# Performance work log

Hardware: AMD Instinct MI355X
Metric: run time of the kernel (lower is better)

## Reference

```python
"""Bidirectional hybrid encoder trunk: DEPTH layers, each a gated parallel-mixer block followed by a squared-ReLU MLP.

Each layer: h = RMSNorm(x); one combined input projection h @ w_in whose columns are partitioned among
  A) bidirectional multi-scale retention (4 heads, rotary q/k, fixed per-head decay gamma^|n-m|, chunkwise-recurrent form,
     per-head GroupNorm, swish gate),
  B) bidirectional S5 diagonal SSM (16 groups x 16 channels, one 64-dim complex diagonal state per group, ZOH,
     associative scan per direction with separate Lambda/dt/B/C, Re(C x) + D u, GELU, GLU projection),
  C) bidirectional gated linear attention (4 heads, low-rank data-dependent key-wise forget gate, chunked form,
     per-head RMSNorm, swish output gate).
Each branch is projected to D_MODEL, merged with per-channel sigmoid gates computed from h, then one output projection;
then x += SqReLU-MLP(RMSNorm(x)). A final RMSNorm is applied.
Input x: (BATCH, SEQ, D_MODEL) float32. Output: (BATCH, SEQ, D_MODEL).
"""
import math
import jax, jax.numpy as jnp
from jax import lax
import numpy as np

D_MODEL = 1024
BATCH = 16
SEQ = 4096
DEPTH = 4

RET_HEADS = 4
RET_DK = 64
RET_DV = 64
RET_CHUNK = 128
RET_W = RET_HEADS * RET_DV
ROPE_BASE = 10000.0

S5_WIDTH = 256
S5_GROUP = 16
S5_GROUPS = S5_WIDTH // S5_GROUP
S5_STATE = 64
DT_MIN = 1e-3
DT_MAX = 1e-1

GLA_HEADS = 4
GLA_DK = 64
GLA_DV = 128
GLA_RANK = 16
GLA_TAU = 16.0
GLA_CHUNK = 64
GLA_KW = GLA_HEADS * GLA_DK
GLA_VW = GLA_HEADS * GLA_DV

N_BRANCH = 3
D_FF = 4 * D_MODEL
EPS = 1e-6

IN_SPLITS = (RET_HEADS * RET_DK, RET_HEADS * RET_DK, RET_W, RET_W, S5_WIDTH,
             GLA_KW, GLA_KW, GLA_VW, GLA_RANK, GLA_VW)
D_IN = 4 * RET_W + S5_WIDTH + 2 * GLA_KW + 2 * GLA_VW + GLA_RANK


def rmsnorm(x, g):
    xf = x.astype(jnp.float32)
    y = xf * lax.rsqrt(jnp.mean(xf * xf, axis=-1, keepdims=True) + EPS)
    return (y * g.astype(jnp.float32)).astype(x.dtype)


def head_norm(o, g, center, dtype):
    if center:
        o = o - jnp.mean(o, axis=-1, keepdims=True)
    o = o * lax.rsqrt(jnp.mean(o * o, axis=-1, keepdims=True) + EPS)
    Bn, L = o.shape[0], o.shape[1]
    return (o.reshape(Bn, L, -1) * g.astype(jnp.float32)).astype(dtype)


def rotary(x, pos):
    d = x.shape[-1]
    inv = 1.0 / (ROPE_BASE ** (jnp.arange(0, d, 2, dtype=jnp.float32) / d))
    ang = pos.astype(jnp.float32)[:, None] * inv[None, :]
    cos = jnp.cos(ang)[None, :, None, :]
    sin = jnp.sin(ang)[None, :, None, :]
    xf = x.astype(jnp.float32)
    x1, x2 = xf[..., : d // 2], xf[..., d // 2:]
    return jnp.concatenate([x1 * cos - x2 * sin, x1 * sin + x2 * cos], axis=-1)


def _retention_state_scan(kv, dec, reverse):
    def step(S, kv_n):
        return dec[None, :, None, None] * S + kv_n, S
    _, prev = lax.scan(step, jnp.zeros_like(kv[:, 0]), jnp.moveaxis(kv, 1, 0), reverse=reverse)
    return jnp.moveaxis(prev, 0, 1)


def retention_bidir(q, k, v):
    Bn, L, H, dk = q.shape
    dv = v.shape[-1]
    C = RET_CHUNK
    N = L // C
    f32 = jnp.float32
    q = q.astype(f32).reshape(Bn, N, C, H, dk) * (dk ** -0.5)
    k = k.astype(f32).reshape(Bn, N, C, H, dk)
    v = v.astype(f32).reshape(Bn, N, C, H, dv)
    log_g = jnp.log1p(-jnp.exp2(-5.0 - jnp.arange(H, dtype=f32)))
    idx = jnp.arange(C, dtype=f32)
    dmat = jnp.exp(log_g[:, None, None] * jnp.abs(idx[:, None] - idx[None, :]))
    s = jnp.einsum('bnihd,bnjhd->bnhij', q, k) * dmat
    o = jnp.einsum('bnhij,bnjhe->bnihe', s, v)
    w_f = jnp.exp(log_g[None, :] * (C - 1.0 - idx)[:, None])
    w_b = jnp.exp(log_g[None, :] * idx[:, None])
    kv_f = jnp.einsum('bnjhd,jh,bnjhe->bnhde', k, w_f, v)
    kv_b = jnp.einsum('bnjhd,jh,bnjhe->bnhde', k, w_b, v)
    dec = jnp.exp(log_g * C)
    S_f = _retention_state_scan(kv_f, dec, False)
    S_b = _retention_state_scan(kv_b, dec, True)
    q_f = jnp.exp(log_g[None, :] * (idx + 1.0)[:, None])
    q_b = jnp.exp(log_g[None, :] * (C - idx)[:, None])
    o = (o + jnp.einsum('bnihd,bnhde->bnihe', q * q_f[:, :, None], S_f)
           + jnp.einsum('bnihd,bnhde->bnihe', q * q_b[:, :, None], S_b))
    return o.reshape(Bn, L, H, dv)


def gla_chunked(q, k, v, log_a, strict):
    Bn, L, H, dk = q.shape
    dv = v.shape[-1]
    C = GLA_CHUNK
    N = L // C
    f32 = jnp.float32
    q = q.astype(f32).reshape(Bn, N, C, H, dk)
    k = k.astype(f32).reshape(Bn, N, C, H, dk)
    v = v.astype(f32).reshape(Bn, N, C, H, dv)
    b = jnp.cumsum(log_a.astype(f32).reshape(Bn, N, C, H, dk), axis=2)
    b_last = b[:, :, -1]
    q_in = q * jnp.exp(b)
    k_in = k * jnp.exp(-b)
    s = jnp.einsum('bnihd,bnjhd->bnhij', q_in, k_in)
    mask = jnp.tril(jnp.ones((C, C), dtype=bool), k=-1 if strict else 0)
    s = jnp.where(mask, s, 0.0)
    o = jnp.einsum('bnhij,bnjhe->bnihe', s, v)
    k_st = k * jnp.exp(b_last[:, :, None] - b)
    kv = jnp.einsum('bnjhd,bnjhe->bnhde', k_st, v)

    def step(S, inp):
        kv_n, dec_n = inp
        return dec_n[..., None] * S + kv_n, S

    _, S_prev = lax.scan(step, jnp.zeros_like(kv[:, 0]),
                         (jnp.moveaxis(kv, 1, 0), jnp.moveaxis(jnp.exp(b_last), 1, 0)))
    o = o + jnp.einsum('bnihd,bnhde->bnihe', q_in, jnp.moveaxis(S_prev, 0, 1))
    return o.reshape(Bn, L, H, dv)


def _lin_rec(e_i, e_j):
    a_i, b_i = e_i
    a_j, b_j = e_j
    return a_j * a_i, a_j * b_i + b_j


def s5_direction(u, lam_re, lam_im, log_dt, b_re, b_im, c_re, c_im, reverse):
    f32 = jnp.float32
    L = u.shape[1]
    lam = lax.complex(lam_re.astype(f32), lam_im.astype(f32))
    dt = jnp.exp(log_dt.astype(f32))[:, None]
    lam_bar = jnp.exp(lam * dt)
    Bm = lax.complex(b_re.astype(f32), b_im.astype(f32))
    B_bar = ((lam_bar - 1.0) / lam)[..., None] * Bm
    Bu = jnp.einsum('blgc,gpc->blgp', u.astype(jnp.complex64), B_bar)
    a = jnp.broadcast_to(lam_bar[None, None], (1, L) + lam_bar.shape)
    _, xs = lax.associative_scan(_lin_rec, (a, Bu), axis=1, reverse=reverse)
    Cm = lax.complex(c_re.astype(f32), c_im.astype(f32))
    return jnp.real(jnp.einsum('blgp,gcp->blgc', xs, Cm))


def setup_inputs(seed: int = 0) -> dict:
    key = jax.random.key(seed)
    ks = jax.random.split(key, 32)
    f32 = jnp.float32

    def nrm(k, shape, scale):
        return jax.random.normal(k, shape, f32) * scale

    G, P, Hc = S5_GROUPS, S5_STATE, S5_GROUP
    lam_im_base = (math.pi * jnp.arange(P, dtype=f32))[None, None, None, :]
    return {
        "x": nrm(ks[0], (BATCH, SEQ, D_MODEL), 1.0),
        "norm1_g": 1.0 + nrm(ks[1], (DEPTH, D_MODEL), 0.02),
        "w_in": nrm(ks[2], (DEPTH, D_MODEL, D_IN), D_MODEL ** -0.5),
        "ret_norm_g": 1.0 + nrm(ks[3], (DEPTH, RET_W), 0.02),
        "s5_lam_re": -0.5 + nrm(ks[4], (DEPTH, 2, G, P), 0.01),
        "s5_lam_im": lam_im_base + nrm(ks[5], (DEPTH, 2, G, P), 0.01),
        "s5_log_dt": jax.random.uniform(ks[6], (DEPTH, 2, G), f32, math.log(DT_MIN), math.log(DT_MAX)),
        "s5_b_re": nrm(ks[7], (DEPTH, 2, G, P, Hc), (2 * Hc) ** -0.5),
        "s5_b_im": nrm(ks[8], (DEPTH, 2, G, P, Hc), (2 * Hc) ** -0.5),
        "s5_c_re": nrm(ks[9], (DEPTH, 2, G, Hc, P), (2 * P) ** -0.5 * 4.0),
        "s5_c_im": nrm(ks[10], (DEPTH, 2, G, Hc, P), (2 * P) ** -0.5 * 4.0),
        "s5_d": nrm(ks[11], (DEPTH, S5_WIDTH), 1.0),
        "gla_w_gate": nrm(ks[12], (DEPTH, 2, GLA_RANK, GLA_KW), GLA_RANK ** -0.5),
        "gla_b_gate": nrm(ks[13], (DEPTH, 2, GLA_KW), 0.1),
        "gla_norm_g": 1.0 + nrm(ks[14], (DEPTH, GLA_VW), 0.02),
        "w_branch_a": nrm(ks[15], (DEPTH, RET_W, D_MODEL), RET_W ** -0.5),
        "w_branch_b": nrm(ks[16], (DEPTH, S5_WIDTH, 2 * D_MODEL), S5_WIDTH ** -0.5),
        "w_branch_c": nrm(ks[17], (DEPTH, GLA_VW, D_MODEL), GLA_VW ** -0.5),
        "w_merge_gate": nrm(ks[18], (DEPTH, D_MODEL, N_BRANCH * D_MODEL), D_MODEL ** -0.5),
        "b_merge_gate": nrm(ks[19], (DEPTH, N_BRANCH * D_MODEL), 0.1),
        "w_out": nrm(ks[20], (DEPTH, D_MODEL, D_MODEL), D_MODEL ** -0.5),
        "norm2_g": 1.0 + nrm(ks[21], (DEPTH, D_MODEL), 0.02),
        "w_ff1": nrm(ks[22], (DEPTH, D_MODEL, D_FF), D_MODEL ** -0.5),
        "w_ff2": nrm(ks[23], (DEPTH, D_FF, D_MODEL), D_FF ** -0.5),
        "final_norm_g": 1.0 + nrm(ks[24], (D_MODEL,), 0.02),
    }


def reference(x, norm1_g, w_in, ret_norm_g, s5_lam_re, s5_lam_im, s5_log_dt, s5_b_re, s5_b_im,
              s5_c_re, s5_c_im, s5_d, gla_w_gate, gla_b_gate, gla_norm_g, w_branch_a, w_branch_b,
              w_branch_c, w_merge_gate, b_merge_gate, w_out, norm2_g, w_ff1, w_ff2, final_norm_g):
    Bn, L, D = x.shape
    dt = x.dtype
    pos = jnp.arange(L)
    split_idx = [int(s) for s in np.cumsum(IN_SPLITS)[:-1]]
    for l in range(DEPTH):
        h = rmsnorm(x, norm1_g[l])
        z = h @ w_in[l]
        a_q, a_k, a_v, a_g, b_u, c_q, c_k, c_v, c_lr, c_r = jnp.split(z, split_idx, axis=-1)

        rq = rotary(a_q.reshape(Bn, L, RET_HEADS, RET_DK), pos)
        rk = rotary(a_k.reshape(Bn, L, RET_HEADS, RET_DK), pos)
        ro = retention_bidir(rq, rk, a_v.reshape(Bn, L, RET_HEADS, RET_DV))
        ro = head_norm(ro, ret_norm_g[l], True, dt) * jax.nn.silu(a_g)
        br_a = ro @ w_branch_a[l]

        u = b_u.astype(jnp.float32).reshape(Bn, L, S5_GROUPS, S5_GROUP)
        y = (s5_direction(u, s5_lam_re[l, 0], s5_lam_im[l, 0], s5_log_dt[l, 0], s5_b_re[l, 0],
                          s5_b_im[l, 0], s5_c_re[l, 0], s5_c_im[l, 0], False)
             + s5_direction(u, s5_lam_re[l, 1], s5_lam_im[l, 1], s5_log_dt[l, 1], s5_b_re[l, 1],
                            s5_b_im[l, 1], s5_c_re[l, 1], s5_c_im[l, 1], True)
             + s5_d[l].astype(jnp.float32).reshape(S5_GROUPS, S5_GROUP) * u)
        y = jax.nn.gelu(y.reshape(Bn, L, S5_WIDTH), approximate=False).astype(dt)
        glu = y @ w_branch_b[l]
        br_b = glu[..., :D] * jax.nn.sigmoid(glu[..., D:])

        gq = c_q.reshape(Bn, L, GLA_HEADS, GLA_DK) * (GLA_DK ** -0.5)
        gk = c_k.reshape(Bn, L, GLA_HEADS, GLA_DK)
        gv = c_v.reshape(Bn, L, GLA_HEADS, GLA_DV)
        lr = c_lr.astype(jnp.float32)
        la_f = (jax.nn.log_sigmoid(lr @ gla_w_gate[l, 0].astype(jnp.float32)
                                   + gla_b_gate[l, 0].astype(jnp.float32)) / GLA_TAU
                ).reshape(Bn, L, GLA_HEADS, GLA_DK)
        la_b = (jax.nn.log_sigmoid(lr @ gla_w_gate[l, 1].astype(jnp.float32)
                                   + gla_b_gate[l, 1].astype(jnp.float32)) / GLA_TAU
                ).reshape(Bn, L, GLA_HEADS, GLA_DK)
        go_f = gla_chunked(gq, gk, gv, la_f, False)
        go_b = jnp.flip(gla_chunked(jnp.flip(gq, 1), jnp.flip(gk, 1), jnp.flip(gv, 1),
                                    jnp.flip(la_b, 1), True), 1)
        go = head_norm(go_f + go_b, gla_norm_g[l], False, dt) * jax.nn.silu(c_r)
        br_c = go @ w_branch_c[l]

        gates = jax.nn.sigmoid(h @ w_merge_gate[l] + b_merge_gate[l])
        g_a, g_b, g_c = jnp.split(gates, N_BRANCH, axis=-1)
        x = x + (g_a * br_a + g_b * br_b + g_c * br_c) @ w_out[l]

        h2 = rmsnorm(x, norm2_g[l])
        x = x + jnp.square(jax.nn.relu(h2 @ w_ff1[l])) @ w_ff2[l]
    return rmsnorm(x, final_norm_g)
```

## Files before the change

kernel.hip:

```cpp
#include <hip/hip_runtime.h>
#include <hip/hip_cooperative_groups.h>
#include <cstdio>
#include <cstdint>
namespace cg = cooperative_groups;

#define LAS __attribute__((address_space(3)))
typedef unsigned short bf16_t;
typedef short bf16x8 __attribute__((ext_vector_type(8)));
typedef float f32x4 __attribute__((ext_vector_type(4)));
typedef float f32x2 __attribute__((ext_vector_type(2)));
typedef unsigned u32x4 __attribute__((ext_vector_type(4)));
typedef unsigned u32x2 __attribute__((ext_vector_type(2)));

#ifndef EN_A
#define EN_A 1
#endif
#ifndef EN_B
#define EN_B 1
#endif
#ifndef EN_C
#define EN_C 1
#endif

constexpr int NTOK = 65536, DM = 1024, SEQ = 4096, DEPTH = 4, DFF = 4096;
constexpr int ZS = 3072;
constexpr int C_RQ = 0, C_RK = 256, C_RV = 512, C_RG = 768, C_SU = 1024, C_GQ = 1280, C_GK = 1536, C_GV = 1792, C_GR = 2304, C_LR = 2816;
constexpr int LDS_BYTES = 131072 + 16;
constexpr size_t ZR_OFF = 0, ZG_OFF = (size_t)65536 * 1024, ZL_OFF = ZG_OFF + (size_t)65536 * 1536;
constexpr float EPS = 1e-6f;

constexpr size_t WS_WZ = 0;
constexpr size_t WS_WG = WS_WZ + 6291456;
constexpr size_t WS_WA = WS_WG + 6291456;
constexpr size_t WS_WB = WS_WA + 524288;
constexpr size_t WS_WC = WS_WB + 1048576;
constexpr size_t WS_WO = WS_WC + 1048576;
constexpr size_t WS_W1 = WS_WO + 2097152;
constexpr size_t WS_W2 = WS_W1 + 8388608;
constexpr size_t WS_T1 = WS_W2 + 8388608;
constexpr size_t WS_T2 = WS_T1 + 8388608;
constexpr size_t WS_UC = WS_T2 + 41943040;
constexpr size_t WS_XL = WS_UC + 41943040;
constexpr size_t WS_H  = WS_XL + 16777216;
constexpr size_t WS_Z  = WS_H + 134217728;
constexpr size_t WS_RO = WS_Z + 402653184;
constexpr size_t WS_Y  = WS_RO + 33554432;
constexpr size_t WS_GO = WS_Y + 33554432;
constexpr size_t WS_GST = WS_GO + 67108864;
constexpr size_t WS_RST = WS_GST + 134217728;
constexpr size_t WS_GDEC = WS_RST + 67108864;
constexpr size_t WS_CTL = WS_GDEC + 2097152;
constexpr size_t WS_END = WS_CTL + 16384;

struct Params { const float* in[25]; float* out; unsigned char* ws; };
struct S5In { const float *lam_re, *lam_im, *log_dt, *b_re, *b_im, *c_re, *c_im, *d; };

__device__ __forceinline__ float bf2f(unsigned b) { return __uint_as_float(b << 16); }
typedef __bf16 bf16v2_t __attribute__((ext_vector_type(2)));
__device__ __forceinline__ unsigned pk2(float lo, float hi) { const f32x2 v = {lo, hi}; const bf16v2_t b = __builtin_convertvector(v, bf16v2_t); return __builtin_bit_cast(unsigned, b); }
__device__ __forceinline__ unsigned f2bf(float f) { return pk2(f, f) & 0xffffu; }

__device__ __forceinline__ float sigmoidf_(float x) { return __builtin_amdgcn_rcpf(1.0f + __expf(-x)); }
__device__ __forceinline__ void sincos_turns(double turns, float& s, float& c) { turns -= rint(turns); const float t = (float)turns; s = __builtin_amdgcn_sinf(t); c = __builtin_amdgcn_cosf(t); }
__device__ __forceinline__ int ltid(int wv) { int lane; asm volatile("v_mbcnt_lo_u32_b32 %0, -1, 0\n\tv_mbcnt_hi_u32_b32 %0, -1, %0" : "=v"(lane)); return wv * 64 + lane; }
__device__ __forceinline__ int lbid() { int t = blockIdx.x; asm volatile("" : "+s"(t)); return t; }
__device__ __forceinline__ int lgdim() { int t = gridDim.x; asm volatile("" : "+s"(t)); return t; }
__device__ __forceinline__ float shx(float v, int mask, int lane) { return __int_as_float(__builtin_amdgcn_ds_bpermute((lane ^ mask) << 2, __float_as_int(v))); }
constexpr double INV2PI = 0.15915494309189533577;
__device__ __forceinline__ f32x2 gelu_pk(f32x2 v) {
    const f32x2 av = __builtin_elementwise_abs(v), d = av * 0.2316418882f + 1.0f;
    f32x2 t; t.x = __builtin_amdgcn_rcpf(d.x); t.y = __builtin_amdgcn_rcpf(d.y);
    f32x2 q = t * 0.5307027145f + (-0.7265760135f); q = q * t + 0.7107068705f; q = q * t + (-0.142248368f); q = q * t + 0.127414796f; q = q * t;
    const f32x2 s = (v * v) * (-0.72134752044f);
    f32x2 e; e.x = __builtin_amdgcn_exp2f(s.x); e.y = __builtin_amdgcn_exp2f(s.y);
    const f32x2 m = v * (q * e), r = v - m;
    f32x2 o; o.x = v.x < 0.f ? m.x : r.x; o.y = v.y < 0.f ? m.y : r.y; return o;
}

namespace pg8 {
constexpr int BM = 256, BK = 64, HALF = 128, HTB = HALF * BK * 2, STAGE_BYTES = 8 * HTB, NXCD = 8, WGM = 8;
__device__ __forceinline__ int lds_byte(int r, int c) { const int st = (r >> 4) * 2 + (c >> 5), rr = r & 15, cc = c & 31, ob = rr * 64 + cc * 2; return st * 1024 + (ob ^ (((ob >> 9) & 1) << 5)); }
__device__ __forceinline__ void stage_rc(int b, int& R, int& C) { const int st = b / 1024, sb = b % 1024, swz = sb ^ (((sb >> 9) & 1) << 5); R = (st >> 1) * 16 + swz / 64; C = (st & 1) * 32 + (swz % 64) / 2; }
__device__ __forceinline__ int perm32(int rho) { const int n = rho >> 4, i = rho & 15; return 8 * (i >> 2) + 4 * n + (i & 3); }

struct Unit { int pm, pn, bt; };

__device__ __forceinline__ void remap(int L, int nM, int nN, int& pm, int& pn) {
    const int nwg = nM * nN; int wgid = L;
    { const int q = nwg / NXCD, r = nwg % NXCD, xcd = wgid % NXCD, off = wgid / NXCD; wgid = (xcd < r ? xcd * (q + 1) : r * (q + 1) + (xcd - r) * q) + off; }
    const int nig = WGM * nN, gid = wgid / nig, fm = gid * WGM, gsz = (nM - fm) < WGM ? (nM - fm) : WGM;
    pm = fm + ((wgid % nig) % gsz); pn = (wgid % nig) / gsz;
}
struct OrderStd {
    const char* A; const char* Bt; int nM, nN, G, c; size_t tA, tB;
    __device__ __forceinline__ void init(const void* A_, int lda, const void* Bt_, int ldb, int M, int N) { A = (const char*)A_; Bt = (const char*)Bt_; nM = M / BM; nN = N / BM; G = lgdim(); c = lbid(); tA = (size_t)BM * lda * 2; tB = (size_t)BM * ldb * 2; }
    __device__ __forceinline__ bool next(int i, Unit& u) const { const long L = (long)i * G + c; if (L >= (long)nM * nN) return false; remap((int)L, nM, nN, u.pm, u.pn); u.bt = 0; return true; }
    __device__ __forceinline__ const char* a_ptr(const Unit& u) const { return A + (size_t)u.pm * tA; }
    __device__ __forceinline__ const char* b_ptr(const Unit& u) const { return Bt + (size_t)u.pn * tB; }
};
struct OrderMerge {
    const char* A; const char* Bt; int nM, G, c; size_t tA, tB;
    __device__ __forceinline__ void init(const void* A_, int lda, const void* Bt_, int ldb, int M) { A = (const char*)A_; Bt = (const char*)Bt_; nM = M / BM; G = lgdim(); c = lbid(); tA = (size_t)BM * lda * 2; tB = (size_t)BM * ldb * 2; }
    __device__ __forceinline__ bool next(int i, Unit& u) const { const int sup = i / 3, seg = i - sup * 3; const long L = (long)sup * G + c; if (L >= (long)nM * 4) return false; int j; remap((int)L, nM, 4, u.pm, j); u.pn = seg * 4 + j; u.bt = 0; return true; }
    __device__ __forceinline__ const char* a_ptr(const Unit& u) const { return A + (size_t)u.pm * tA; }
    __device__ __forceinline__ const char* b_ptr(const Unit& u) const { return Bt + (size_t)u.pn * tB; }
};
struct OrderBatch {
    const char* A; const char* Bt; int nM, nN, G, c; size_t tA, tB, gA, gB;
    __device__ __forceinline__ void init(const void* A_, int lda, size_t gA_, const void* Bt_, int ldb, size_t gB_, int nM_, int nN_) { A = (const char*)A_; Bt = (const char*)Bt_; nM = nM_; nN = nN_; G = lgdim(); c = lbid(); tA = (size_t)BM * lda * 2; tB = (size_t)BM * ldb * 2; gA = gA_; gB = gB_; }
    __device__ __forceinline__ bool next(int i, Unit& u) const {
        const long L = (long)i * G + c; const int per = nM * nN; if (L >= 16L * per) return false;
        const int x = (int)(L & 7), r = (int)(L >> 3), npx = 2 * per;
        const int g = 2 * x + r / per, t = r % per; (void)npx;
        u.bt = g; u.pm = t / nN; u.pn = t % nN; return true; }
    __device__ __forceinline__ const char* a_ptr(const Unit& u) const { return A + (size_t)u.bt * gA + (size_t)u.pm * tA; }
    __device__ __forceinline__ const char* b_ptr(const Unit& u) const { return Bt + (size_t)u.bt * gB + (size_t)u.pn * tB; }
};

template <bool ALIGN_EPI = true, bool SP2 = true, class Epi, class Sched>
__device__ __forceinline__ void gemm_phase(LAS unsigned char* lds, const Sched& S, const Epi& E, const int K, const int lda, const int ldb, const int wv) {
    int tid_ = ltid(wv);
    const int tid = tid_, wid = __builtin_amdgcn_readfirstlane(tid >> 6), lane = tid & 63, wr = wid >> 2, wc = wid & 3, fr = lane & 15, fq = lane >> 4;
    const int nt = K / BK;
    unsigned voffA[2], voffB[2];
#pragma unroll
    for (int i = 0; i < 2; ++i) { int R, C; stage_rc(tid * 16 + i * 8192, R, C); const int Rb = Epi::PERM ? ((R & ~31) + perm32(R & 31)) : R;
        voffA[i] = (unsigned)(R * lda + C) * 2u; voffB[i] = (unsigned)(Rb * ldb + C) * 2u; }
    const size_t kstep = (size_t)(BK * 2);
    const size_t hstepA = (size_t)HALF * lda * 2, hstepB = (size_t)HALF * ldb * 2;
    const unsigned ldsw = (unsigned)wid * 1024u;
    const int aoff = lds_byte(wr * 64 + fr, fq * 8), boff = lds_byte(wc * 32 + fr, fq * 8);
#define PG8_SA(b, h) (((b) * 2 + (h)) * HTB)
#define PG8_SB(b, h) ((4 + (b) * 2 + (h)) * HTB)
#define PG8_STAGE(bufoff, gbase, voff) do { _Pragma("unroll") for (int _i = 0; _i < 2; ++_i) \
        __builtin_amdgcn_global_load_lds((const unsigned*)((const char*)(gbase) + (voff)[_i]), (LAS unsigned*)(lds + (bufoff) + ldsw + _i * 8192), 16, 0, 0); } while (0)
#define PG8_LDA(dst, b, h) do { _Pragma("unroll") for (int m = 0; m < 4; ++m) _Pragma("unroll") for (int k = 0; k < 2; ++k) dst[m][k] = *(const LAS bf16x8*)(lds + PG8_SA(b, h) + aoff + m * 2048 + k * 1024); } while (0)
#define PG8_LDB(dst, b, h) do { _Pragma("unroll") for (int n = 0; n < 2; ++n) _Pragma("unroll") for (int k = 0; k < 2; ++k) dst[n][k] = *(const LAS bf16x8*)(lds + PG8_SB(b, h) + boff + n * 2048 + k * 1024); } while (0)
#define PG8_MMA(ai, bj, At, Bt) do { __builtin_amdgcn_s_setprio(1); _Pragma("unroll") for (int m = 0; m < 4; ++m) _Pragma("unroll") for (int n = 0; n < 2; ++n) _Pragma("unroll") for (int k = 0; k < 2; ++k) \
        acc[ai][bj][m][n] = __builtin_amdgcn_mfma_f32_16x16x32_bf16(Bt[n][k], At[m][k], acc[ai][bj][m][n], 0, 0, 0); __builtin_amdgcn_s_setprio(0); } while (0)
#define PG8_WAIT_V(n) asm volatile("s_waitcnt vmcnt(" #n ")" ::: "memory")
#define PG8_WAIT_L(n) asm volatile("s_waitcnt lgkmcnt(" #n ")" ::: "memory")
#define PG8_BAR __builtin_amdgcn_s_barrier()
#define PG8_SCHED __builtin_amdgcn_sched_barrier(0)
    Unit cur, nxt; int ui = 0;
    if (!S.next(0, cur)) return;
    f32x4 acc[2][2][4][2];
#pragma unroll
    for (int a = 0; a < 2; ++a)
#pragma unroll
        for (int b = 0; b < 2; ++b)
#pragma unroll
            for (int m = 0; m < 4; ++m)
#pragma unroll
                for (int n = 0; n < 2; ++n) acc[a][b][m][n] = (f32x4){0.f, 0.f, 0.f, 0.f};
    bf16x8 At[4][2], B0[2][2], B1[2][2];
    const char* cA = S.a_ptr(cur); const char* cB = S.b_ptr(cur);
    if constexpr (SP2) {
        PG8_STAGE(PG8_SB(0, 0), cB, voffB); PG8_STAGE(PG8_SB(0, 1), cB + hstepB, voffB); PG8_STAGE(PG8_SA(0, 0), cA, voffA); PG8_STAGE(PG8_SA(0, 1), cA + hstepA, voffA);
        if (wr == 1) PG8_BAR;
        PG8_WAIT_V(2); PG8_BAR;
        PG8_STAGE(PG8_SB(1, 0), cB + kstep, voffB); PG8_STAGE(PG8_SA(1, 0), cA + kstep, voffA); PG8_STAGE(PG8_SB(1, 1), cB + hstepB + kstep, voffB);
        PG8_WAIT_V(6); PG8_BAR;
    } else {
    PG8_STAGE(PG8_SB(0, 0), cB, voffB); PG8_STAGE(PG8_SA(0, 0), cA, voffA); PG8_STAGE(PG8_SB(0, 1), cB + hstepB, voffB); PG8_STAGE(PG8_SA(0, 1), cA + hstepA, voffA);
    if (wr == 1) PG8_BAR;
    PG8_WAIT_V(4); PG8_BAR;
    PG8_STAGE(PG8_SB(1, 0), cB + kstep, voffB); PG8_STAGE(PG8_SA(1, 0), cA + kstep, voffA); PG8_STAGE(PG8_SB(1, 1), cB + hstepB + kstep, voffB);
    PG8_WAIT_V(6); PG8_BAR;
    }
    for (;;) {
        const bool has_next = S.next(ui + 1, nxt);
        const char* nA = has_next ? S.a_ptr(nxt) : cA; const char* nB = has_next ? S.b_ptr(nxt) : cB;
        for (int t = 0; t < nt; t += 2) {
            const bool last = (t == nt - 2);
            const char* a1 = cA + (size_t)(t + 1) * kstep;
            const char* a2 = last ? nA : cA + (size_t)(t + 2) * kstep; const char* b2 = last ? nB : cB + (size_t)(t + 2) * kstep;
            const char* a3 = a2 + kstep; const char* b3 = b2 + kstep;
            if constexpr (SP2) {
            PG8_LDB(B0, 0, 0); PG8_LDB(B1, 0, 1); PG8_SCHED; PG8_LDA(At, 0, 0); PG8_STAGE(PG8_SA(1, 1), a1 + hstepA, voffA);
            PG8_WAIT_V(8); PG8_WAIT_L(0); PG8_BAR; PG8_MMA(0, 0, At, B0); PG8_MMA(0, 1, At, B1); PG8_BAR; PG8_SCHED;
            PG8_LDA(At, 0, 1); PG8_STAGE(PG8_SB(0, 0), b2, voffB); PG8_STAGE(PG8_SB(0, 1), b2 + hstepB, voffB); PG8_STAGE(PG8_SA(0, 0), a2, voffA);
            PG8_WAIT_V(8); PG8_WAIT_L(0); PG8_BAR; PG8_MMA(1, 0, At, B0); PG8_MMA(1, 1, At, B1); PG8_BAR; PG8_SCHED;
            PG8_LDB(B0, 1, 0); PG8_LDB(B1, 1, 1); PG8_SCHED; PG8_LDA(At, 1, 0); PG8_STAGE(PG8_SA(0, 1), a2 + hstepA, voffA);
            PG8_WAIT_V(8); PG8_WAIT_L(0); PG8_BAR; PG8_MMA(0, 0, At, B0); PG8_MMA(0, 1, At, B1); PG8_BAR; PG8_SCHED;
            PG8_LDA(At, 1, 1); PG8_STAGE(PG8_SB(1, 0), b3, voffB); PG8_STAGE(PG8_SB(1, 1), b3 + hstepB, voffB); PG8_STAGE(PG8_SA(1, 0), a3, voffA);
            PG8_WAIT_V(8); PG8_WAIT_L(0); PG8_BAR; PG8_MMA(1, 0, At, B0); PG8_MMA(1, 1, At, B1); PG8_BAR; PG8_SCHED;
            } else {
            PG8_LDB(B0, 0, 0); PG8_SCHED; PG8_LDA(At, 0, 0); PG8_STAGE(PG8_SA(1, 1), a1 + hstepA, voffA);
            PG8_WAIT_L(8); PG8_BAR; PG8_WAIT_L(0); PG8_MMA(0, 0, At, B0); PG8_BAR; PG8_SCHED;
            PG8_LDB(B1, 0, 1); PG8_STAGE(PG8_SB(0, 0), b2, voffB);
            PG8_BAR; PG8_WAIT_L(0); PG8_MMA(0, 1, At, B1); PG8_BAR;
            PG8_LDA(At, 0, 1); PG8_STAGE(PG8_SA(0, 0), a2, voffA);
            PG8_BAR; PG8_WAIT_L(0); PG8_MMA(1, 0, At, B0); PG8_BAR; PG8_SCHED;
            PG8_STAGE(PG8_SB(0, 1), b2 + hstepB, voffB);
            PG8_WAIT_V(6); PG8_BAR; PG8_MMA(1, 1, At, B1); PG8_BAR;
            PG8_LDB(B0, 1, 0); PG8_SCHED; PG8_LDA(At, 1, 0); PG8_STAGE(PG8_SA(0, 1), a2 + hstepA, voffA);
            PG8_WAIT_L(8); PG8_BAR; PG8_WAIT_L(0); PG8_MMA(0, 0, At, B0); PG8_BAR; PG8_SCHED;
            PG8_LDB(B1, 1, 1); PG8_STAGE(PG8_SB(1, 0), b3, voffB);
            PG8_BAR; PG8_WAIT_L(0); PG8_MMA(0, 1, At, B1); PG8_BAR;
            PG8_LDA(At, 1, 1); PG8_STAGE(PG8_SA(1, 0), a3, voffA);
            PG8_BAR; PG8_WAIT_L(0); PG8_MMA(1, 0, At, B0); PG8_BAR; PG8_SCHED;
            PG8_STAGE(PG8_SB(1, 1), b3 + hstepB, voffB);
            PG8_WAIT_V(6); PG8_BAR; PG8_MMA(1, 1, At, B1); PG8_BAR;
            }
        }
        if constexpr (ALIGN_EPI) { if (wr == 0) PG8_BAR; }
        { const int l2 = ltid(wv) & 63; E(acc, cur, wr, wc, l2 & 15, l2 >> 4); }
        if (!has_next) break;
#pragma unroll
        for (int a = 0; a < 2; ++a)
#pragma unroll
            for (int b = 0; b < 2; ++b)
#pragma unroll
                for (int m = 0; m < 4; ++m)
#pragma unroll
                    for (int n = 0; n < 2; ++n) acc[a][b][m][n] = (f32x4){0.f, 0.f, 0.f, 0.f};
        cur = nxt; cA = nA; cB = nB; ++ui;
        if constexpr (ALIGN_EPI) { if (wr == 1) PG8_BAR; }
    }
    PG8_WAIT_V(0);
    if constexpr (!ALIGN_EPI) { if (wr == 0) PG8_BAR; }
    PG8_BAR;
#undef PG8_SA
#undef PG8_SB
#undef PG8_STAGE
#undef PG8_LDA
#undef PG8_LDB
#undef PG8_MMA
#undef PG8_WAIT_V
#undef PG8_WAIT_L
#undef PG8_BAR
#undef PG8_SCHED
}

typedef const f32x4 (&AccRef)[2][2][4][2];

struct EpiZ {
    static constexpr bool PERM = true; bf16_t* z; bf16_t* uc;
    __device__ __forceinline__ void operator()(AccRef acc, const Unit& u, int wr, int wc, int fr, int fq) const {
        const int row0 = u.pm * BM + wr * 64 + fr;
#pragma unroll
        for (int ai = 0; ai < 2; ++ai)
#pragma unroll
            for (int m = 0; m < 4; ++m) { const int r = row0 + ai * HALF + m * 16;
#pragma unroll
                for (int bj = 0; bj < 2; ++bj) { const f32x4 v0 = acc[ai][bj][m][0], v1 = acc[ai][bj][m][1];
                    u32x4 w; w.x = pk2(v0[0], v0[1]); w.y = pk2(v0[2], v0[3]); w.z = pk2(v1[0], v1[1]); w.w = pk2(v1[2], v1[3]);
                    const int c0 = u.pn * BM + bj * HALF + wc * 32 + 8 * fq;
                    if (u.pn == 4) { const int cc = c0 - C_SU, g = cc >> 4, c8 = cc & 15, b = r >> 12, t = r & 4095;
                        *(u32x4*)(uc + ((size_t)(g * 1024 + b * 64 + (t >> 6)) * 1280 + (t & 63) * 16 + c8)) = w; }
                    else { const int tb = r >> 6, i = r & 63; size_t off;
                        if (c0 < 1024) off = ZR_OFF + ((size_t)(tb * 4 + ((c0 >> 6) & 3)) * 64 + i) * 256 + (c0 >> 8) * 64 + (c0 & 63);
                        else if (c0 < C_GV) off = ZG_OFF + ((size_t)(tb * 4 + (((c0 - C_GQ) >> 6) & 3)) * 64 + i) * 384 + ((c0 - C_GQ) >> 8) * 64 + (c0 & 63);
                        else if (c0 < C_LR) { const int cc = c0 - C_GV, sec = cc >> 9, hh = (cc >> 7) & 3; off = ZG_OFF + ((size_t)(tb * 4 + hh) * 64 + i) * 384 + 128 + sec * 128 + (cc & 127); }
                        else off = ZL_OFF + (size_t)r * 16 + (c0 - C_LR);
                        if (c0 < C_LR + 16) *(u32x4*)(z + off) = w; } } }
    }
};
struct EpiXloc {
    static constexpr bool PERM = false; float* X;
    __device__ __forceinline__ void operator()(AccRef acc, const Unit& u, int wr, int wc, int fr, int fq) const {
        float* base = X + (size_t)u.bt * 1024 * 256; const int row0 = u.pm * BM + wr * 64 + fr, col0 = wc * 32 + 4 * fq;
#pragma unroll
        for (int ai = 0; ai < 2; ++ai)
#pragma unroll
            for (int m = 0; m < 4; ++m) { float* rowp = base + (size_t)(row0 + ai * HALF + m * 16) * 256 + col0;
#pragma unroll
                for (int bj = 0; bj < 2; ++bj)
#pragma unroll
                    for (int n = 0; n < 2; ++n) *(f32x4*)(rowp + bj * HALF + n * 16) = acc[ai][bj][m][n]; }
    }
};
struct EpiS5Y {
    static constexpr bool PERM = true; bf16_t* Y;
    __device__ __forceinline__ void operator()(AccRef acc, const Unit& u, int wr, int wc, int fr, int fq) const {
        const int row0 = u.pm * BM + wr * 64 + fr;
#pragma unroll
        for (int ai = 0; ai < 2; ++ai)
#pragma unroll
            for (int m = 0; m < 4; ++m) { const int r = row0 + ai * HALF + m * 16;
                const int b = r >> 6, n = r & 63;
#pragma unroll
                for (int bj = 0; bj < 2; ++bj) { const f32x4 v0 = acc[ai][bj][m][0], v1 = acc[ai][bj][m][1];
                    const f32x2 a = gelu_pk((f32x2){v0[0], v0[1]}), bb = gelu_pk((f32x2){v0[2], v0[3]}), c = gelu_pk((f32x2){v1[0], v1[1]}), d = gelu_pk((f32x2){v1[2], v1[3]});
                    u32x4 w; w.x = pk2(a.x, a.y); w.y = pk2(bb.x, bb.y); w.z = pk2(c.x, c.y); w.w = pk2(d.x, d.y);
                    const int c0 = u.pn * BM + bj * HALF + wc * 32 + 8 * fq, t = c0 >> 4, c8 = c0 & 15;
                    *(u32x4*)(Y + (size_t)(b * SEQ + n * 64 + t) * 256 + u.bt * 16 + c8) = w; } }
    }
};
template <int ACT  > struct EpiBf16 {
    static constexpr bool PERM = true; bf16_t* O; int ldc;
    __device__ __forceinline__ void operator()(AccRef acc, const Unit& u, int wr, int wc, int fr, int fq) const {
        const int row0 = u.pm * BM + wr * 64 + fr, col0 = u.pn * BM + wc * 32 + 8 * fq;
#pragma unroll
        for (int ai = 0; ai < 2; ++ai)
#pragma unroll
            for (int m = 0; m < 4; ++m) { bf16_t* rowp = O + (size_t)(row0 + ai * HALF + m * 16) * ldc + col0;
#pragma unroll
                for (int bj = 0; bj < 2; ++bj) { f32x4 v0 = acc[ai][bj][m][0], v1 = acc[ai][bj][m][1];
                    if (ACT == 1) {
#pragma unroll
                        for (int j = 0; j < 4; ++j) { const float a = __builtin_amdgcn_fmed3f(v0[j], 0.f, 3.0e38f), b = __builtin_amdgcn_fmed3f(v1[j], 0.f, 3.0e38f); v0[j] = a * a; v1[j] = b * b; } }
                    u32x4 w; w.x = pk2(v0[0], v0[1]); w.y = pk2(v0[2], v0[3]); w.z = pk2(v1[0], v1[1]); w.w = pk2(v1[2], v1[3]);
                    *(u32x4*)(rowp + bj * HALF) = w; } }
    }
};
struct EpiGLU {
    static constexpr bool PERM = true; bf16_t* O;
    __device__ __forceinline__ void operator()(AccRef acc, const Unit& u, int wr, int wc, int fr, int fq) const {
        const int row0 = u.pm * BM + wr * 64 + fr, col0 = u.pn * HALF + wc * 32 + 8 * fq;
#pragma unroll
        for (int ai = 0; ai < 2; ++ai)
#pragma unroll
            for (int m = 0; m < 4; ++m) { bf16_t* rowp = O + (size_t)(row0 + ai * HALF + m * 16) * DM + col0;
                f32x4 v0 = acc[ai][0][m][0], v1 = acc[ai][0][m][1]; const f32x4 g0 = acc[ai][1][m][0], g1 = acc[ai][1][m][1];
#pragma unroll
                for (int j = 0; j < 4; ++j) { v0[j] *= sigmoidf_(g0[j]); v1[j] *= sigmoidf_(g1[j]); }
                u32x4 w; w.x = pk2(v0[0], v0[1]); w.y = pk2(v0[2], v0[3]); w.z = pk2(v1[0], v1[1]); w.w = pk2(v1[2], v1[3]);
                *(u32x4*)rowp = w; }
    }
};
struct EpiMerge {
    static constexpr bool PERM = true; const bf16_t* br; bf16_t* mg; const float* bias;
    __device__ __forceinline__ void operator()(AccRef acc, const Unit& u, int wr, int wc, int fr, int fq) const {
        const int seg = u.pn >> 2, j = u.pn & 3;
        const int row0 = u.pm * BM + wr * 64 + fr, ch0 = j * BM + wc * 32 + 8 * fq;
        const bf16_t* brs = br + (size_t)seg * NTOK * DM;
        f32x4 bv[2][2];
#pragma unroll
        for (int bj = 0; bj < 2; ++bj)
#pragma unroll
            for (int n = 0; n < 2; ++n) bv[bj][n] = *(const f32x4*)(bias + seg * DM + ch0 + bj * HALF + 4 * n);
#pragma unroll
        for (int ai = 0; ai < 2; ++ai)
#pragma unroll
            for (int m = 0; m < 4; ++m) { const size_t ro = (size_t)(row0 + ai * HALF + m * 16) * DM + ch0;
#pragma unroll
                for (int bj = 0; bj < 2; ++bj) { const f32x4 a0 = acc[ai][bj][m][0] + bv[bj][0], a1 = acc[ai][bj][m][1] + bv[bj][1];
                    const u32x4 bw = *(const u32x4*)(brs + ro + bj * HALF);
                    float r[8];
                    r[0] = bf2f(bw.x & 0xffffu) * sigmoidf_(a0[0]); r[1] = bf2f(bw.x >> 16) * sigmoidf_(a0[1]); r[2] = bf2f(bw.y & 0xffffu) * sigmoidf_(a0[2]); r[3] = bf2f(bw.y >> 16) * sigmoidf_(a0[3]);
                    r[4] = bf2f(bw.z & 0xffffu) * sigmoidf_(a1[0]); r[5] = bf2f(bw.z >> 16) * sigmoidf_(a1[1]); r[6] = bf2f(bw.w & 0xffffu) * sigmoidf_(a1[2]); r[7] = bf2f(bw.w >> 16) * sigmoidf_(a1[3]);
                    if (seg != 0) { const u32x4 mw = *(const u32x4*)(mg + ro + bj * HALF);
                        r[0] += bf2f(mw.x & 0xffffu); r[1] += bf2f(mw.x >> 16); r[2] += bf2f(mw.y & 0xffffu); r[3] += bf2f(mw.y >> 16);
                        r[4] += bf2f(mw.z & 0xffffu); r[5] += bf2f(mw.z >> 16); r[6] += bf2f(mw.w & 0xffffu); r[7] += bf2f(mw.w >> 16); }
                    u32x4 w; w.x = pk2(r[0], r[1]); w.y = pk2(r[2], r[3]); w.z = pk2(r[4], r[5]); w.w = pk2(r[6], r[7]);
                    *(u32x4*)(mg + ro + bj * HALF) = w; } }
    }
};
struct EpiRes {
    static constexpr bool PERM = false; static constexpr int PMODE = 0; const float* Xin; float* X;
    __device__ __forceinline__ void operator()(AccRef acc, const Unit& u, int wr, int wc, int fr, int fq) const {
        const int row0 = u.pm * BM + wr * 64 + fr, col0 = u.pn * BM + wc * 32 + 4 * fq;
#pragma unroll
        for (int ai = 0; ai < 2; ++ai)
#pragma unroll
            for (int m = 0; m < 4; ++m) { const size_t ro = (size_t)(row0 + ai * HALF + m * 16) * DM + col0;
#pragma unroll
                for (int bj = 0; bj < 2; ++bj)
#pragma unroll
                    for (int n = 0; n < 2; ++n) { *(f32x4*)(X + ro + bj * HALF + n * 16) = *(const f32x4*)(Xin + ro + bj * HALF + n * 16) + acc[ai][bj][m][n]; } }
    }
};
}

__device__ __forceinline__ float wave_sum(float v, int lane) {
#pragma unroll
    for (int o = 1; o < 64; o <<= 1) v += shx(v, o, lane);
    return v;
}
__device__ __forceinline__ void rmsnorm_phase(const float* xin, float* xcopy, const float* g, bf16_t* h, const int wv) {
    const int tid = ltid(wv), lane = tid & 63, wave = tid >> 6, step = lgdim() * 8;
    f32x4 gv[4];
#pragma unroll
    for (int i = 0; i < 4; ++i) gv[i] = *(const f32x4*)(g + i * 256 + lane * 4);
    int row = lbid() * 8 + wave; f32x4 v[4], nv[4];
    if (row < NTOK) {
#pragma unroll
        for (int i = 0; i < 4; ++i) v[i] = *(const f32x4*)(xin + (size_t)row * DM + i * 256 + lane * 4); }
    for (; row < NTOK; row += step) {
        if (row + step < NTOK) {
#pragma unroll
            for (int i = 0; i < 4; ++i) nv[i] = *(const f32x4*)(xin + (size_t)(row + step) * DM + i * 256 + lane * 4); }
        float s = 0.f;
#pragma unroll
        for (int i = 0; i < 4; ++i) s += v[i][0] * v[i][0] + v[i][1] * v[i][1] + v[i][2] * v[i][2] + v[i][3] * v[i][3];
        s = wave_sum(s, lane); const float rs = __builtin_amdgcn_rsqf(s * (1.0f / DM) + EPS);
#pragma unroll
        for (int i = 0; i < 4; ++i) { u32x2 w; w.x = pk2(v[i][0] * rs * gv[i][0], v[i][1] * rs * gv[i][1]); w.y = pk2(v[i][2] * rs * gv[i][2], v[i][3] * rs * gv[i][3]);
            *(u32x2*)(h + (size_t)row * DM + i * 256 + lane * 4) = w;
            if (xcopy) *(f32x4*)(xcopy + (size_t)row * DM + i * 256 + lane * 4) = v[i]; }
#pragma unroll
        for (int i = 0; i < 4; ++i) v[i] = nv[i];
    }
}
__device__ __forceinline__ void final_norm_phase(float* x, const float* g, const int wv) {
    const int tid = ltid(wv), lane = tid & 63, wave = tid >> 6;
    f32x4 gv[4];
#pragma unroll
    for (int i = 0; i < 4; ++i) gv[i] = *(const f32x4*)(g + i * 256 + lane * 4);
    for (int row = lbid() * 8 + wave; row < NTOK; row += lgdim() * 8) {
        float* xr = x + (size_t)row * DM; f32x4 v[4]; float s = 0.f;
#pragma unroll
        for (int i = 0; i < 4; ++i) { v[i] = *(const f32x4*)(xr + i * 256 + lane * 4); s += v[i][0] * v[i][0] + v[i][1] * v[i][1] + v[i][2] * v[i][2] + v[i][3] * v[i][3]; }
        s = wave_sum(s, lane); const float rs = __builtin_amdgcn_rsqf(s * (1.0f / DM) + EPS);
#pragma unroll
        for (int i = 0; i < 4; ++i) *(f32x4*)(xr + i * 256 + lane * 4) = v[i] * rs * gv[i];
    }
}

template <class Map>
__device__ __forceinline__ void conv_issue(const float* src, int Nsrc, int ntn, int t, int tid, Map map, float (&r)[8]) {
    const int tn = t % ntn, tk = t / ntn;
#pragma unroll
    for (int it = 0; it < 8; ++it) { const int idx = it * 512 + tid, kk = idx >> 6, nn = idx & 63; const int col = map(tn * 64 + nn);
        r[it] = col >= 0 ? src[(size_t)(tk * 64 + kk) * Nsrc + col] : 0.f; }
}
template <class Map>
__device__ __forceinline__ void conv_T(LAS unsigned char* lds, const float* src, int K, int Nsrc, bf16_t* dst, int Ndst, Map map, const int wv) {
    LAS float* tile = (LAS float*)lds;
    const int tid = ltid(wv), ntn = Ndst / 64, ntiles = ntn * (K / 64), G = lgdim();
    float cur[8], nx1[8], nx2[8];
    int t = lbid();
    if (t < ntiles) conv_issue(src, Nsrc, ntn, t, tid, map, cur);
    if (t + G < ntiles) conv_issue(src, Nsrc, ntn, t + G, tid, map, nx1);
    for (; t < ntiles; t += G) {
        if (t + 2 * G < ntiles) conv_issue(src, Nsrc, ntn, t + 2 * G, tid, map, nx2);
        const int tn = t % ntn, tk = t / ntn;
#pragma unroll
        for (int it = 0; it < 8; ++it) { const int idx = it * 512 + tid, kk = idx >> 6, nn = idx & 63; tile[nn * 65 + kk] = cur[it]; }
        asm volatile("s_waitcnt lgkmcnt(0)\n\ts_barrier" ::: "memory");
        { const int nn = tid >> 3, sg = tid & 7; LAS const float* tp = tile + nn * 65 + sg * 8;
          u32x4 w; w.x = pk2(tp[0], tp[1]); w.y = pk2(tp[2], tp[3]); w.z = pk2(tp[4], tp[5]); w.w = pk2(tp[6], tp[7]);
          *(u32x4*)(dst + (size_t)(tn * 64 + nn) * K + tk * 64 + sg * 8) = w; }
        asm volatile("s_waitcnt lgkmcnt(0)\n\ts_barrier" ::: "memory");
#pragma unroll
        for (int it = 0; it < 8; ++it) { cur[it] = nx1[it]; nx1[it] = nx2[it]; }
    }
}
struct MapId { __device__ __forceinline__ int operator()(int n) const { return n; } };
struct MapZ { __device__ __forceinline__ int operator()(int n) const { return n < 2304 ? n : (n < 2816 ? n + 16 : (n < 2832 ? n - 512 : -1)); } };
struct MapGLU { __device__ __forceinline__ int operator()(int n) const { const int pn = n >> 8, bj = (n >> 7) & 1, i = n & 127; return bj * 1024 + pn * 128 + i; } };

__device__ __forceinline__ void s5_prep(LAS unsigned char* lds, const S5In p, int l, int unit, bf16_t* T1t, bf16_t* T2t, const int wv) {
    const int tid = ltid(wv), g = unit >> 4, c = unit & 15;
    LAS f32x2* Lpow = (LAS f32x2*)lds;
    LAS f32x2* Bb = (LAS f32x2*)(lds + 66560);
    LAS f32x2* Wm = (LAS f32x2*)(lds + 66560 + 16384);
    LAS float* Kt = (LAS float*)(lds + 66560 + 32768);
    const float* lam_re = p.lam_re + (size_t)l * 2048; const float* lam_im = p.lam_im + (size_t)l * 2048; const float* log_dt = p.log_dt + (size_t)l * 32;
    const float* b_re = p.b_re + (size_t)l * 32768; const float* b_im = p.b_im + (size_t)l * 32768;
    const float* c_re = p.c_re + (size_t)l * 32768; const float* c_im = p.c_im + (size_t)l * 32768;
    {
        const int dp = tid >> 2, dir = dp >> 6, pp = dp & 63, q4 = tid & 3;
        const float lr = lam_re[(dir * 16 + g) * 64 + pp], li = lam_im[(dir * 16 + g) * 64 + pp], dt = __expf(log_dt[dir * 16 + g]);
        for (int tau = q4; tau <= 64; tau += 4) { const float mag = __expf(lr * dt * (float)tau); float s, cs; sincos_turns((double)li * (double)dt * (double)tau * INV2PI, s, cs);
            Lpow[(dir * 64 + pp) * 65 + tau] = (f32x2){mag * cs, mag * s}; }
        const float mag1 = __expf(lr * dt); float s1, c1; sincos_turns((double)li * (double)dt * INV2PI, s1, c1);
        const float nr = mag1 * c1 - 1.0f, ni = mag1 * s1, den = 1.0f / (lr * lr + li * li);
        const float rr = (nr * lr + ni * li) * den, ri = (ni * lr - nr * li) * den;
#pragma unroll
        for (int e = 0; e < 4; ++e) { const int cp = q4 * 4 + e; const float br = b_re[((dir * 16 + g) * 64 + pp) * 16 + cp], bi = b_im[((dir * 16 + g) * 64 + pp) * 16 + cp];
            Bb[(dir * 64 + pp) * 16 + cp] = (f32x2){rr * br - ri * bi, rr * bi + ri * br}; }
    }
    __syncthreads();
#pragma unroll
    for (int k = 0; k < 4; ++k) { const int idx = tid + 512 * k, dir = idx >> 10, pp = (idx >> 4) & 63;
        const float cr = c_re[((dir * 16 + g) * 16 + c) * 64 + pp], ci = c_im[((dir * 16 + g) * 16 + c) * 64 + pp]; const f32x2 b = Bb[idx];
        Wm[idx] = (f32x2){cr * b.x - ci * b.y, cr * b.y + ci * b.x}; }
    __syncthreads();
#pragma unroll
    for (int k = 0; k < 4; ++k) { const int idx = tid + 512 * k, dir = idx >> 10, tau = (idx >> 4) & 63, cp = idx & 15; float s = 0.f;
        for (int pp = 0; pp < 64; ++pp) { const f32x2 w = Wm[(dir * 64 + pp) * 16 + cp], L = Lpow[(dir * 64 + pp) * 65 + tau]; s += w.x * L.x - w.y * L.y; }
        Kt[idx] = s; }
    __syncthreads();
    const float Dv = p.d[l * 256 + g * 16 + c];
    for (int k = 0; k < 20; ++k) { const int seg = tid + 512 * k, t = seg / 160, sk = seg - t * 160; float v[8];
        if (sk < 128) { const int s = sk >> 1, c0 = (sk & 1) * 8;
#pragma unroll
            for (int e = 0; e < 8; ++e) { const int cp = c0 + e; float a = 0.f; if (t >= s) a += Kt[(t - s) * 16 + cp]; if (s >= t) a += Kt[1024 + (s - t) * 16 + cp]; if (s == t && cp == c) a += Dv; v[e] = a; } }
        else { const int kk = (sk - 128) * 8, which = kk >> 6, p0 = kk & 63, dir = which >> 1, im = which & 1, tau = dir == 0 ? t + 1 : 64 - t;
#pragma unroll
            for (int e = 0; e < 8; ++e) { const int pp = p0 + e; const float cr = c_re[((dir * 16 + g) * 16 + c) * 64 + pp], ci = c_im[((dir * 16 + g) * 16 + c) * 64 + pp]; const f32x2 L = Lpow[(dir * 64 + pp) * 65 + tau];
                v[e] = im ? -(cr * L.y + ci * L.x) : (cr * L.x - ci * L.y); } }
        u32x4 w; w.x = pk2(v[0], v[1]); w.y = pk2(v[2], v[3]); w.z = pk2(v[4], v[5]); w.w = pk2(v[6], v[7]);
        *(u32x4*)(T2t + ((size_t)g * 1024 + t * 16 + c) * 1280 + sk * 8) = w; }
#pragma unroll
    for (int k = 0; k < 4; ++k) { const int seg = tid + 512 * k, rr = seg >> 7, sk = seg & 127, dir = rr >> 3, ri = (rr >> 2) & 1, pp = 4 * c + (rr & 3), s = sk >> 1, c0 = (sk & 1) * 8;
        const f32x2 L = Lpow[(dir * 64 + pp) * 65 + (dir == 0 ? 63 - s : s)]; float v[8];
#pragma unroll
        for (int e = 0; e < 8; ++e) { const f32x2 b = Bb[(dir * 64 + pp) * 16 + c0 + e]; v[e] = ri ? (L.x * b.y + L.y * b.x) : (L.x * b.x - L.y * b.y); }
        u32x4 w; w.x = pk2(v[0], v[1]); w.y = pk2(v[2], v[3]); w.z = pk2(v[4], v[5]); w.w = pk2(v[6], v[7]);
        *(u32x4*)(T1t + ((size_t)g * 256 + dir * 128 + ri * 64 + pp) * 1024 + sk * 8) = w; }
    __syncthreads();
}
constexpr int L_BF = 0, L_BB = 16640, L_QIN = 33280, L_KIN = 42496, L_P = 51712, L_VT = 60928, L_ST = 79360, L_LR = 97792  , L_WG = 102912  ,
              L_BG = 113152  , L_TOT = 113664, L_NG = 117760  ;
constexpr int GS = 40;
constexpr int RS = 72;
template <int DV, bool GATED> struct Bla {
    const bf16_t* z; const bf16_t* zl; const float* wg; const float* bg; bf16_t* st; float* dec; const float* ng; bf16_t* out; int ldo;
};
__device__ __forceinline__ void lds_barrier() { asm volatile("s_waitcnt lgkmcnt(0)\n\ts_barrier" ::: "memory"); }
__device__ __forceinline__ bf16x8 frag(LAS const bf16_t* base, int row0, int kb, int lane) { return *(LAS const bf16x8*)(base + (row0 + (lane & 15)) * RS + kb * 32 + (lane >> 4) * 8); }
__device__ __forceinline__ void unpack4(u32x2 w, float* o) { o[0] = bf2f(w.x & 0xffffu); o[1] = bf2f(w.x >> 16); o[2] = bf2f(w.y & 0xffffu); o[3] = bf2f(w.y >> 16); }

template <int DV, bool GATED, bool S2> struct BlaRegs { u32x2 k0, k1, q0, q1; u32x4 lrf; u32x4 v[DV / 64]; u32x4 st[2][DV / 64]; u32x4 og[DV / 64]; };
template <int DV, bool GATED, bool S2>
__device__ __forceinline__ void bla_issue(const Bla<DV, GATED>& P, int unit, int tid, BlaRegs<DV, GATED, S2>& R) {
    const int b = unit >> 8, n = (unit >> 2) & 63, h = unit & 3, j = tid >> 3, sg = tid & 7; const int tok0 = b * SEQ + n * 64;
    constexpr int ROW = 128 + 2 * DV;
    const bf16_t* zr = P.z + ((size_t)((b * 64 + n) * 4 + h) * 64 + j) * ROW;
    R.k0 = *(const u32x2*)(zr + 64 + sg * 4); R.k1 = *(const u32x2*)(zr + 64 + 32 + sg * 4);
    if (S2) { R.q0 = __builtin_nontemporal_load((const u32x2*)(zr + sg * 4)); R.q1 = __builtin_nontemporal_load((const u32x2*)(zr + 32 + sg * 4)); }
    constexpr int NV = DV / 8;
#pragma unroll
    for (int q = 0; q < NV / 8; ++q) R.v[q] = *(const u32x4*)(zr + 128 + sg * NV + q * 8);
    if (GATED) { const int lane = tid & 63, jt = (tid >> 6) & 3;
        R.lrf = (lane < 32) ? *(const u32x4*)(P.zl + (size_t)(tok0 + jt * 16 + (lane & 15)) * 16 + (lane >> 4) * 8) : (u32x4){0u, 0u, 0u, 0u}; }
    if (S2) {
#pragma unroll
        for (int dir = 0; dir < 2; ++dir) { const bf16_t* stb = P.st + ((size_t)((b * 4 + h) * 2 + dir) * 64 + n) * (DV * 64);
#pragma unroll
            for (int q = 0; q < DV / 64; ++q) { const int sgi = tid + 512 * q, e = sgi >> 3, d8 = (sgi & 7) * 8; R.st[dir][q] = __builtin_nontemporal_load((const u32x4*)(stb + e * 64 + d8)); } }
#pragma unroll
        for (int q = 0; q < NV / 8; ++q) R.og[q] = __builtin_nontemporal_load((const u32x4*)(zr + 128 + DV + sg * NV + q * 8));
    }
}
template <int DV, bool GATED>
__device__ __forceinline__ void bla_head_consts(LAS unsigned char* lds, const Bla<DV, GATED>& P, int h, int tid) {
    LAS bf16_t* wgt = (LAS bf16_t*)(lds + L_WG); LAS bf16_t* lra = (LAS bf16_t*)(lds + L_LR); LAS float* bgs = (LAS float*)(lds + L_BG); LAS float* ngs = (LAS float*)(lds + L_NG);
    if (GATED) {
#pragma unroll
        for (int k = 0; k < 4; ++k) { const int idx = tid + 512 * k, dir = idx >> 10, r = (idx >> 6) & 15, d = idx & 63; wgt[(dir * 64 + d) * GS + r] = (bf16_t)f2bf(P.wg[(dir * 16 + r) * 256 + h * 64 + d]); }
#pragma unroll
        for (int k = 0; k < 4; ++k) { const int idx = tid + 512 * k, c = idx >> 4, r = 16 + (idx & 15); wgt[c * GS + r] = 0; }
        for (int idx = tid; idx < 1024; idx += 512) lra[(idx >> 4) * GS + 16 + (idx & 15)] = 0;
        if (tid < 128) bgs[tid] = P.bg[(tid >> 6) * 256 + h * 64 + (tid & 63)];
    }
    if (tid < DV) ngs[tid] = P.ng[h * DV + tid];
    lds_barrier();
}

template <int DV, bool GATED, bool S2>
__device__ __forceinline__ void bla_front(LAS unsigned char* lds, const BlaRegs<DV, GATED, S2>& R, int n, int h, int tid, float (&klo)[4], float (&khi)[4], float (&qlo)[4], float (&qhi)[4]) {
    const int j = tid >> 3, sg = tid & 7;
    LAS float* bf = (LAS float*)(lds + L_BF); LAS float* bb = (LAS float*)(lds + L_BB); LAS bf16_t* vT = (LAS bf16_t*)(lds + L_VT);
    unpack4(R.k0, klo); unpack4(R.k1, khi);
    if (S2) { unpack4(R.q0, qlo); unpack4(R.q1, qhi);
#pragma unroll
        for (int e = 0; e < 4; ++e) { qlo[e] *= 0.125f; qhi[e] *= 0.125f; } }
    if (!GATED) {
        const float pos = (float)(n * 64 + j);
#pragma unroll
        for (int e = 0; e < 4; ++e) { const int i = sg * 4 + e; const float inv = __builtin_amdgcn_exp2f(-(float)i * (13.287712379549449f / 32.0f)); float s, c; sincos_turns((double)pos * (double)inv * INV2PI, s, c);
            const float a = klo[e], bq = khi[e]; klo[e] = a * c - bq * s; khi[e] = a * s + bq * c;
            if (S2) { const float a2 = qlo[e], b2 = qhi[e]; qlo[e] = a2 * c - b2 * s; qhi[e] = a2 * s + b2 * c; } }
    }
    if (S2) {
        constexpr int NV = DV / 8;
#pragma unroll
        for (int q = 0; q < NV / 8; ++q) { const u32x4 w = R.v[q]; const int e0 = sg * NV + q * 8;
            vT[(e0 + 0) * RS + j] = (bf16_t)(w.x & 0xffffu); vT[(e0 + 1) * RS + j] = (bf16_t)(w.x >> 16); vT[(e0 + 2) * RS + j] = (bf16_t)(w.y & 0xffffu); vT[(e0 + 3) * RS + j] = (bf16_t)(w.y >> 16);
            vT[(e0 + 4) * RS + j] = (bf16_t)(w.z & 0xffffu); vT[(e0 + 5) * RS + j] = (bf16_t)(w.z >> 16); vT[(e0 + 6) * RS + j] = (bf16_t)(w.w & 0xffffu); vT[(e0 + 7) * RS + j] = (bf16_t)(w.w >> 16); }
    } else {
        constexpr int NV = DV / 8, RSV = DV + 16;
#pragma unroll
        for (int q = 0; q < NV / 8; ++q) *(LAS u32x4*)(vT + j * RSV + sg * NV + q * 8) = R.v[q];
    }
    if (GATED) {
        LAS bf16_t* lra = (LAS bf16_t*)(lds + L_LR); LAS const bf16_t* wgt = (LAS const bf16_t*)(lds + L_WG); LAS const float* bgs = (LAS const float*)(lds + L_BG); LAS float* tot = (LAS float*)(lds + L_TOT);
        {
            const int lane = tid & 63, wave = tid >> 6; (void)lra;
            bf16x8 a; { const u32x4 w = R.lrf; a = __builtin_bit_cast(bf16x8, w); }
#pragma unroll
            for (int k = 0; k < 4; ++k) { const int t = wave + 8 * k, jt = t & 3, ct = t >> 2;
                const bf16x8 bq = *(LAS const bf16x8*)(wgt + (ct * 16 + (lane & 15)) * GS + (lane >> 4) * 8);
                f32x4 acc = {0.f, 0.f, 0.f, 0.f}; acc = __builtin_amdgcn_mfma_f32_16x16x32_bf16(a, bq, acc, 0, 0, 0);
                const int c = ct * 16 + (lane & 15); const float bias = bgs[c]; LAS float* dst = (c < 64 ? bf : bb) + (c & 63);
#pragma unroll
                for (int r = 0; r < 4; ++r) { const float x = acc[r] + bias; dst[(jt * 16 + (lane >> 4) * 4 + r) * 65] = (fminf(x, 0.f) - __logf(1.0f + __expf(-fabsf(x)))) * 0.0625f; } }
        }
        lds_barrier();
        {
            const int d = tid & 63, s8 = tid >> 6; float run = 0.f;
#pragma unroll
            for (int jj = 0; jj < 8; ++jj) { run += bf[(s8 * 8 + jj) * 65 + d]; bf[(s8 * 8 + jj) * 65 + d] = run; }
            tot[s8 * 64 + d] = run; run = 0.f;
#pragma unroll
            for (int jj = 7; jj >= 0; --jj) { run += bb[(s8 * 8 + jj) * 65 + d]; bb[(s8 * 8 + jj) * 65 + d] = run; }
            tot[512 + s8 * 64 + d] = run;
            lds_barrier();
            float of = 0.f, ob = 0.f;
#pragma unroll
            for (int s = 0; s < 8; ++s) { if (s < s8) of += tot[s * 64 + d]; if (s > s8) ob += tot[512 + s * 64 + d]; }
#pragma unroll
            for (int jj = 0; jj < 8; ++jj) { bf[(s8 * 8 + jj) * 65 + d] += of; bb[(s8 * 8 + jj) * 65 + d] += ob; }
        }
        lds_barrier();
    }
}

template <int DV, bool GATED>
__device__ __forceinline__ void bla_stage1(LAS unsigned char* lds, const Bla<DV, GATED>& P, int unit, const BlaRegs<DV, GATED, false>& R, int tid) {
    const int b = unit >> 8, n = (unit >> 2) & 63, h = unit & 3;
    const int lane = tid & 63, wave = tid >> 6, j = tid >> 3, sg = tid & 7;
    LAS float* bf = (LAS float*)(lds + L_BF); LAS float* bb = (LAS float*)(lds + L_BB); LAS bf16_t* vT = (LAS bf16_t*)(lds + L_VT);
    float klo[4], khi[4], qlo[4], qhi[4];
    bla_front<DV, GATED, false>(lds, R, n, h, tid, klo, khi, qlo, qhi);
    const float lgam = __logf(1.0f - __builtin_amdgcn_exp2f(-5.0f - (float)h)), cf = __expf((float)(63 - j) * lgam), cb = __expf((float)j * lgam);
    constexpr int KS = 80;
    LAS bf16_t* ksf = (LAS bf16_t*)(lds + L_QIN); LAS bf16_t* ksb = (LAS bf16_t*)(lds + L_QIN + 10240);
#pragma unroll
    for (int half = 0; half < 2; ++half) { float vf[4], vb[4];
#pragma unroll
        for (int e = 0; e < 4; ++e) { const int d = half * 32 + sg * 4 + e; const float kv = half ? khi[e] : klo[e];
            vf[e] = kv * (GATED ? __expf(bf[63 * 65 + d] - bf[j * 65 + d]) : cf); vb[e] = kv * (GATED ? __expf(bb[d] - bb[j * 65 + d]) : cb); }
        u32x2 wf, wb; wf.x = pk2(vf[0], vf[1]); wf.y = pk2(vf[2], vf[3]); wb.x = pk2(vb[0], vb[1]); wb.y = pk2(vb[2], vb[3]);
        *(LAS u32x2*)(ksf + j * KS + half * 32 + sg * 4) = wf; *(LAS u32x2*)(ksb + j * KS + half * 32 + sg * 4) = wb; }
    if (GATED && tid < 128) { const int dir = tid >> 6, d = tid & 63; P.dec[((size_t)((b * 4 + h) * 2 + dir) * 64 + n) * 64 + d] = __expf(dir ? bb[d] : bf[63 * 65 + d]); }
    lds_barrier();
    constexpr int NT = DV / 32, RSV = DV + 16;
    {
        const int g = lane >> 4, q = (lane & 15) >> 2, p = lane & 3, dt4 = wave & 3;
        const unsigned vaddr = (unsigned)(unsigned long long)(vT) + (unsigned)(((8 * g + q) * RSV + (wave >> 2) * 16 + 4 * p) * 2);
        const unsigned aaddr_f = (unsigned)(unsigned long long)(ksf) + (unsigned)(((8 * g + q) * KS + dt4 * 16 + 4 * p) * 2), aaddr_b = aaddr_f + 10240u;
        u32x2 bq[NT][2][2], af[2][2], ab[2][2];
        if constexpr (DV == 128) { asm volatile("ds_read_b64_tr_b16 %0, %20 offset:0\n\t" "ds_read_b64_tr_b16 %1, %20 offset:1152\n\t" "ds_read_b64_tr_b16 %2, %20 offset:9216\n\t" "ds_read_b64_tr_b16 %3, %20 offset:10368\n\t" "ds_read_b64_tr_b16 %4, %20 offset:64\n\t" "ds_read_b64_tr_b16 %5, %20 offset:1216\n\t" "ds_read_b64_tr_b16 %6, %20 offset:9280\n\t" "ds_read_b64_tr_b16 %7, %20 offset:10432\n\t" "ds_read_b64_tr_b16 %8, %20 offset:128\n\t" "ds_read_b64_tr_b16 %9, %20 offset:1280\n\t" "ds_read_b64_tr_b16 %10, %20 offset:9344\n\t" "ds_read_b64_tr_b16 %11, %20 offset:10496\n\t" "ds_read_b64_tr_b16 %12, %20 offset:192\n\t" "ds_read_b64_tr_b16 %13, %20 offset:1344\n\t" "ds_read_b64_tr_b16 %14, %20 offset:9408\n\t" "ds_read_b64_tr_b16 %15, %20 offset:10560\n\t" "ds_read_b64_tr_b16 %16, %21 offset:0\n\t" "ds_read_b64_tr_b16 %17, %21 offset:640\n\t" "ds_read_b64_tr_b16 %18, %21 offset:5120\n\t" "ds_read_b64_tr_b16 %19, %21 offset:5760\n\t" "s_waitcnt lgkmcnt(0)" : "=&v"(bq[0][0][0]), "=&v"(bq[0][0][1]), "=&v"(bq[0][1][0]), "=&v"(bq[0][1][1]), "=&v"(bq[1][0][0]), "=&v"(bq[1][0][1]), "=&v"(bq[1][1][0]), "=&v"(bq[1][1][1]), "=&v"(bq[2][0][0]), "=&v"(bq[2][0][1]), "=&v"(bq[2][1][0]), "=&v"(bq[2][1][1]), "=&v"(bq[3][0][0]), "=&v"(bq[3][0][1]), "=&v"(bq[3][1][0]), "=&v"(bq[3][1][1]), "=&v"(af[0][0]), "=&v"(af[0][1]), "=&v"(af[1][0]), "=&v"(af[1][1]) : "v"(vaddr), "v"(aaddr_f) : "memory");
            asm volatile("ds_read_b64_tr_b16 %0, %4 offset:0\n\t" "ds_read_b64_tr_b16 %1, %4 offset:640\n\t" "ds_read_b64_tr_b16 %2, %4 offset:5120\n\t" "ds_read_b64_tr_b16 %3, %4 offset:5760\n\t" "s_waitcnt lgkmcnt(0)" : "=&v"(ab[0][0]), "=&v"(ab[0][1]), "=&v"(ab[1][0]), "=&v"(ab[1][1]) : "v"(aaddr_b) : "memory"); }
        else { asm volatile("ds_read_b64_tr_b16 %0, %12 offset:0\n\t" "ds_read_b64_tr_b16 %1, %12 offset:640\n\t" "ds_read_b64_tr_b16 %2, %12 offset:5120\n\t" "ds_read_b64_tr_b16 %3, %12 offset:5760\n\t" "ds_read_b64_tr_b16 %4, %12 offset:64\n\t" "ds_read_b64_tr_b16 %5, %12 offset:704\n\t" "ds_read_b64_tr_b16 %6, %12 offset:5184\n\t" "ds_read_b64_tr_b16 %7, %12 offset:5824\n\t" "ds_read_b64_tr_b16 %8, %13 offset:0\n\t" "ds_read_b64_tr_b16 %9, %13 offset:640\n\t" "ds_read_b64_tr_b16 %10, %13 offset:5120\n\t" "ds_read_b64_tr_b16 %11, %13 offset:5760\n\t" "s_waitcnt lgkmcnt(0)" : "=&v"(bq[0][0][0]), "=&v"(bq[0][0][1]), "=&v"(bq[0][1][0]), "=&v"(bq[0][1][1]), "=&v"(bq[1][0][0]), "=&v"(bq[1][0][1]), "=&v"(bq[1][1][0]), "=&v"(bq[1][1][1]), "=&v"(af[0][0]), "=&v"(af[0][1]), "=&v"(af[1][0]), "=&v"(af[1][1]) : "v"(vaddr), "v"(aaddr_f) : "memory");
            asm volatile("ds_read_b64_tr_b16 %0, %4 offset:0\n\t" "ds_read_b64_tr_b16 %1, %4 offset:640\n\t" "ds_read_b64_tr_b16 %2, %4 offset:5120\n\t" "ds_read_b64_tr_b16 %3, %4 offset:5760\n\t" "s_waitcnt lgkmcnt(0)" : "=&v"(ab[0][0]), "=&v"(ab[0][1]), "=&v"(ab[1][0]), "=&v"(ab[1][1]) : "v"(aaddr_b) : "memory"); }
#pragma unroll
        for (int dir = 0; dir < 2; ++dir) {
            bf16_t* stb = P.st + ((size_t)((b * 4 + h) * 2 + dir) * 64 + n) * (DV * 64);
#pragma unroll
            for (int k = 0; k < NT; ++k) { const int et = (wave >> 2) + 2 * k; f32x4 acc = {0.f, 0.f, 0.f, 0.f};
#pragma unroll
                for (int kb = 0; kb < 2; ++kb) { const u32x2 a0 = dir ? ab[kb][0] : af[kb][0], a1 = dir ? ab[kb][1] : af[kb][1];
                    const u32x4 aw = {a0.x, a0.y, a1.x, a1.y}, bw = {bq[k][kb][0].x, bq[k][kb][0].y, bq[k][kb][1].x, bq[k][kb][1].y};
                    acc = __builtin_amdgcn_mfma_f32_16x16x32_bf16(__builtin_bit_cast(bf16x8, aw), __builtin_bit_cast(bf16x8, bw), acc, 0, 0, 0); }
                u32x2 w; w.x = pk2(acc[0], acc[1]); w.y = pk2(acc[2], acc[3]);
                *(u32x2*)(stb + (et * 16 + (lane & 15)) * 64 + dt4 * 16 + (lane >> 4) * 4) = w; }
        }
    }
    lds_barrier();
}

template <int DV, bool GATED>
__device__ __forceinline__ void bla_stage2(LAS unsigned char* lds, const Bla<DV, GATED>& P, int unit, const BlaRegs<DV, GATED, true>& R, int tid) {
    const int b = unit >> 8, n = (unit >> 2) & 63, h = unit & 3;
    const int lane = tid & 63, wave = tid >> 6, j = tid >> 3, sg = tid & 7; const int tok0 = b * SEQ + n * 64;
    LAS float* bf = (LAS float*)(lds + L_BF); LAS float* bb = (LAS float*)(lds + L_BB); LAS bf16_t* vT = (LAS bf16_t*)(lds + L_VT);
    LAS bf16_t* qin = (LAS bf16_t*)(lds + L_QIN); LAS bf16_t* kin = (LAS bf16_t*)(lds + L_KIN); LAS bf16_t* Pm = (LAS bf16_t*)(lds + L_P); LAS bf16_t* ST = (LAS bf16_t*)(lds + L_ST);
    float klo[4], khi[4], qlo[4], qhi[4];
    bla_front<DV, GATED, true>(lds, R, n, h, tid, klo, khi, qlo, qhi);
    const float lgam = __logf(1.0f - __builtin_amdgcn_exp2f(-5.0f - (float)h));
    constexpr int NT = DV / 32;
    f32x4 oacc[NT];
#pragma unroll
    for (int k = 0; k < NT; ++k) oacc[k] = (f32x4){0.f, 0.f, 0.f, 0.f};
#pragma unroll
    for (int dir = 0; dir < 2; ++dir) {
        LAS const float* bx = dir ? bb : bf;
        const float bret = (float)(dir ? 64 - j : j + 1) * lgam, eq = __expf(bret), ek = __expf(-bret);
#pragma unroll
        for (int half = 0; half < 2; ++half) { float qv[4], kv4[4];
#pragma unroll
            for (int e = 0; e < 4; ++e) { const int d = half * 32 + sg * 4 + e;
                if (GATED) { const float bv = bx[j * 65 + d]; qv[e] = (half ? qhi[e] : qlo[e]) * __expf(bv); kv4[e] = (half ? khi[e] : klo[e]) * __expf(-bv); }
                else { qv[e] = (half ? qhi[e] : qlo[e]) * eq; kv4[e] = (half ? khi[e] : klo[e]) * ek; } }
            u32x2 wq, wk; wq.x = pk2(qv[0], qv[1]); wq.y = pk2(qv[2], qv[3]); wk.x = pk2(kv4[0], kv4[1]); wk.y = pk2(kv4[2], kv4[3]);
            *(LAS u32x2*)(qin + j * RS + half * 32 + sg * 4) = wq; *(LAS u32x2*)(kin + j * RS + half * 32 + sg * 4) = wk; }
#pragma unroll
        for (int q = 0; q < DV / 64; ++q) { const int sgi = tid + 512 * q, e = sgi >> 3, d8 = (sgi & 7) * 8; *(LAS u32x4*)(ST + e * RS + d8) = R.st[dir][q]; }
        lds_barrier();
#pragma unroll
        for (int k = 0; k < 2; ++k) { const int t = wave + 8 * k, it = t & 3, jt = t >> 2; f32x4 acc = {0.f, 0.f, 0.f, 0.f};
#pragma unroll
            for (int kb = 0; kb < 2; ++kb) acc = __builtin_amdgcn_mfma_f32_16x16x32_bf16(frag(qin, it * 16, kb, lane), frag(kin, jt * 16, kb, lane), acc, 0, 0, 0);
            const int jj = jt * 16 + (lane & 15);
#pragma unroll
            for (int r = 0; r < 4; ++r) { const int ii = it * 16 + (lane >> 4) * 4 + r; const bool keep = dir ? (jj > ii) : (jj <= ii); Pm[ii * RS + jj] = (bf16_t)f2bf(keep ? acc[r] : 0.f); } }
        lds_barrier();
#pragma unroll
        for (int k = 0; k < NT; ++k) { const int t = wave + 8 * k, it = t & 3, et = t >> 2;
#pragma unroll
            for (int kb = 0; kb < 2; ++kb) oacc[k] = __builtin_amdgcn_mfma_f32_16x16x32_bf16(frag(Pm, it * 16, kb, lane), frag(vT, et * 16, kb, lane), oacc[k], 0, 0, 0);
#pragma unroll
            for (int kb = 0; kb < 2; ++kb) oacc[k] = __builtin_amdgcn_mfma_f32_16x16x32_bf16(frag(qin, it * 16, kb, lane), frag(ST, et * 16, kb, lane), oacc[k], 0, 0, 0); }
        lds_barrier();
    }
    constexpr int OS = DV + 4; LAS float* ob = (LAS float*)lds; LAS const float* ngs = (LAS const float*)(lds + L_NG);
#pragma unroll
    for (int k = 0; k < NT; ++k) { const int t = wave + 8 * k, it = t & 3, et = t >> 2;
#pragma unroll
        for (int r = 0; r < 4; ++r) ob[(it * 16 + (lane >> 4) * 4 + r) * OS + et * 16 + (lane & 15)] = oacc[k][r]; }
    lds_barrier();
    {
        constexpr int NV = DV / 8; float v[NV]; float s = 0.f;
#pragma unroll
        for (int e = 0; e < NV; ++e) { v[e] = ob[j * OS + sg * NV + e]; s += v[e]; }
        if (!GATED) { s += shx(s, 1, lane); s += shx(s, 2, lane); s += shx(s, 4, lane); const float mean = s * (1.0f / DV);
#pragma unroll
            for (int e = 0; e < NV; ++e) v[e] -= mean; }
        float q = 0.f;
#pragma unroll
        for (int e = 0; e < NV; ++e) q += v[e] * v[e];
        q += shx(q, 1, lane); q += shx(q, 2, lane); q += shx(q, 4, lane);
        const float rs = __builtin_amdgcn_rsqf(q * (1.0f / DV) + EPS);
        bf16_t* op = P.out + (size_t)(tok0 + j) * P.ldo + h * DV + sg * NV;
#pragma unroll
        for (int q8 = 0; q8 < NV / 8; ++q8) { const u32x4 gw = R.og[q8]; float gt[8];
            gt[0] = bf2f(gw.x & 0xffffu); gt[1] = bf2f(gw.x >> 16); gt[2] = bf2f(gw.y & 0xffffu); gt[3] = bf2f(gw.y >> 16); gt[4] = bf2f(gw.z & 0xffffu); gt[5] = bf2f(gw.z >> 16); gt[6] = bf2f(gw.w & 0xffffu); gt[7] = bf2f(gw.w >> 16);
            float r[8];
#pragma unroll
            for (int e = 0; e < 8; ++e) { const float y = v[q8 * 8 + e] * rs * ngs[sg * NV + q8 * 8 + e]; r[e] = y * gt[e] * sigmoidf_(gt[e]); }
            u32x4 w; w.x = pk2(r[0], r[1]); w.y = pk2(r[2], r[3]); w.z = pk2(r[4], r[5]); w.w = pk2(r[6], r[7]);
            *(u32x4*)(op + q8 * 8) = w; }
    }
    lds_barrier();
}
template <int DV, bool GATED>
__device__ __forceinline__ void bla_phase1(LAS unsigned char* lds, const Bla<DV, GATED>& P, const int wv) {
    const int tid = ltid(wv), G = lgdim(); int u = lbid(), hl = -1;
    BlaRegs<DV, GATED, false> cur, nx1, nx2;
    if (u < 4096) bla_issue<DV, GATED, false>(P, u, tid, cur);
    if (u + G < 4096) bla_issue<DV, GATED, false>(P, u + G, tid, nx1);
    for (; u < 4096; u += G) {
        if (u + 2 * G < 4096) bla_issue<DV, GATED, false>(P, u + 2 * G, tid, nx2);
        if ((u & 3) != hl) { hl = u & 3; bla_head_consts<DV, GATED>(lds, P, hl, tid); }
        bla_stage1<DV, GATED>(lds, P, u, cur, tid);
        cur = nx1; nx1 = nx2;
    }
}
template <int DV, bool GATED>
__device__ __forceinline__ void bla_phase2(LAS unsigned char* lds, const Bla<DV, GATED>& P, const int wv) {
    const int tid = ltid(wv), G = lgdim(); int u = lbid(), hl = -1;
    BlaRegs<DV, GATED, true> cur, nx1, nx2;
    if (u < 4096) bla_issue<DV, GATED, true>(P, u, tid, cur);
    if (u + G < 4096) bla_issue<DV, GATED, true>(P, u + G, tid, nx1);
    for (; u < 4096; u += G) {
        if (u + 2 * G < 4096) bla_issue<DV, GATED, true>(P, u + 2 * G, tid, nx2);
        if ((u & 3) != hl) { hl = u & 3; bla_head_consts<DV, GATED>(lds, P, hl, tid); }
        bla_stage2<DV, GATED>(lds, P, u, cur, tid);
        cur = nx1; nx1 = nx2;
    }
}

__device__ __forceinline__ void bla_scan_pair(int gi, int ri, int si, bf16_t* gst, const float* gdec, bf16_t* rst, const S5In p, int l, const float* Xl, bf16_t* Uc) {
    const int gd8 = gi & 7, ge = (gi >> 3) & 127, gbhd = gi >> 10, gdir = gbhd & 1;
    bf16_t* gbase = gst + (size_t)gbhd * 64 * 128 * 64 + ge * 64 + gd8 * 8; const float* dbase = gdec + (size_t)gbhd * 64 * 64 + gd8 * 8;
    const bool hasr = ri >= 0; const int rr = hasr ? ri : 0;
    const int rd8 = rr & 7, re = (rr >> 3) & 63, rbhd = rr >> 9, rdir = rbhd & 1, rh = (rbhd >> 1) & 3;
    bf16_t* rbase = rst + (size_t)rbhd * 64 * 64 * 64 + re * 64 + rd8 * 8;
    const float cdec = __expf(64.0f * __logf(1.0f - __builtin_amdgcn_exp2f(-5.0f - (float)rh)));
    float S[8], T[8];
#pragma unroll
    for (int k = 0; k < 8; ++k) { S[k] = 0.f; T[k] = 0.f; }
    const bool hass = si >= 0; const int sx = hass ? si : 0;
    const int spp = sx & 63, sdir = (sx >> 6) & 1, sg5 = (sx >> 7) & 15, sb = sx >> 11;
    float Lr = 0.f, Li = 0.f, xr = 0.f, xi = 0.f;
    if (hass) { const float lr = p.lam_re[(size_t)l * 2048 + (sdir * 16 + sg5) * 64 + spp], li = p.lam_im[(size_t)l * 2048 + (sdir * 16 + sg5) * 64 + spp], dt = __expf(p.log_dt[l * 32 + sdir * 16 + sg5]);
        const float mag = __expf(lr * dt * 64.f); float sn, cs; sincos_turns((double)li * (double)dt * 64.0 * INV2PI, sn, cs); Lr = mag * cs; Li = mag * sn; }
    const size_t srow0 = (size_t)sg5 * 1024 + sb * 64;
#pragma unroll 1
    for (int bt = 0; bt < 8; ++bt) {
        u32x4 kw[8], rw[8]; f32x4 d0[8], d1[8];
#pragma unroll
        for (int s = 0; s < 8; ++s) { const int stp = bt * 8 + s, n = gdir ? 63 - stp : stp, nr = rdir ? 63 - stp : stp;
            kw[s] = __builtin_nontemporal_load((const u32x4*)(gbase + (size_t)n * 8192)); d0[s] = *(const f32x4*)(dbase + n * 64); d1[s] = *(const f32x4*)(dbase + n * 64 + 4);
            rw[s] = hasr ? __builtin_nontemporal_load((const u32x4*)(rbase + (size_t)nr * 4096)) : (u32x4){0u, 0u, 0u, 0u}; }
        float ar[8], ai[8];
#pragma unroll
        for (int s = 0; s < 8; ++s) { const int stp = bt * 8 + s, n5 = sdir ? 63 - stp : stp; ar[s] = hass ? Xl[(srow0 + n5) * 256 + sdir * 128 + spp] : 0.f; ai[s] = hass ? Xl[(srow0 + n5) * 256 + sdir * 128 + 64 + spp] : 0.f; }
#pragma unroll
        for (int s = 0; s < 8; ++s) { const int stp = bt * 8 + s, n = gdir ? 63 - stp : stp, nr = rdir ? 63 - stp : stp;
            { u32x4 w; w.x = pk2(S[0], S[1]); w.y = pk2(S[2], S[3]); w.z = pk2(S[4], S[5]); w.w = pk2(S[6], S[7]); *(u32x4*)(gbase + (size_t)n * 8192) = w; }
            const u32x4 k4 = kw[s];
            S[0] = d0[s][0] * S[0] + bf2f(k4.x & 0xffffu); S[1] = d0[s][1] * S[1] + bf2f(k4.x >> 16); S[2] = d0[s][2] * S[2] + bf2f(k4.y & 0xffffu); S[3] = d0[s][3] * S[3] + bf2f(k4.y >> 16);
            S[4] = d1[s][0] * S[4] + bf2f(k4.z & 0xffffu); S[5] = d1[s][1] * S[5] + bf2f(k4.z >> 16); S[6] = d1[s][2] * S[6] + bf2f(k4.w & 0xffffu); S[7] = d1[s][3] * S[7] + bf2f(k4.w >> 16);
            if (hasr) { u32x4 w; w.x = pk2(T[0], T[1]); w.y = pk2(T[2], T[3]); w.z = pk2(T[4], T[5]); w.w = pk2(T[6], T[7]); *(u32x4*)(rbase + (size_t)nr * 4096) = w;
                const u32x4 r4 = rw[s];
                T[0] = cdec * T[0] + bf2f(r4.x & 0xffffu); T[1] = cdec * T[1] + bf2f(r4.x >> 16); T[2] = cdec * T[2] + bf2f(r4.y & 0xffffu); T[3] = cdec * T[3] + bf2f(r4.y >> 16);
                T[4] = cdec * T[4] + bf2f(r4.z & 0xffffu); T[5] = cdec * T[5] + bf2f(r4.z >> 16); T[6] = cdec * T[6] + bf2f(r4.w & 0xffffu); T[7] = cdec * T[7] + bf2f(r4.w >> 16); }
            if (hass) { const int n5 = sdir ? 63 - stp : stp;
                Uc[(srow0 + n5) * 1280 + 1024 + sdir * 128 + spp] = (bf16_t)f2bf(xr); Uc[(srow0 + n5) * 1280 + 1024 + sdir * 128 + 64 + spp] = (bf16_t)f2bf(xi);
                const float nr2 = Lr * xr - Li * xi + ar[s], ni2 = Lr * xi + Li * xr + ai[s]; xr = nr2; xi = ni2; } }
    }
}
__device__ __forceinline__ void s5_scan_item(const S5In p, int l, int idx, const float* Xl, bf16_t* Uc) {
    const int pp = idx & 63, dir = (idx >> 6) & 1, g = (idx >> 7) & 15, b = idx >> 11;
    const float lr = p.lam_re[(size_t)l * 2048 + (dir * 16 + g) * 64 + pp], li = p.lam_im[(size_t)l * 2048 + (dir * 16 + g) * 64 + pp], dt = __expf(p.log_dt[l * 32 + dir * 16 + g]);
    const float mag = __expf(lr * dt * 64.f); float s, cs; sincos_turns((double)li * (double)dt * 64.0 * INV2PI, s, cs);
    const float Lr = mag * cs, Li = mag * s; float xr = 0.f, xi = 0.f;
    const size_t row0 = (size_t)g * 1024 + b * 64;
#pragma unroll 1
    for (int bt = 0; bt < 4; ++bt) { float ar[16], ai[16];
#pragma unroll
        for (int q = 0; q < 16; ++q) { const int st = bt * 16 + q, n = dir ? 63 - st : st; ar[q] = Xl[(row0 + n) * 256 + dir * 128 + pp]; ai[q] = Xl[(row0 + n) * 256 + dir * 128 + 64 + pp]; }
#pragma unroll
        for (int q = 0; q < 16; ++q) { const int st = bt * 16 + q, n = dir ? 63 - st : st;
            Uc[(row0 + n) * 1280 + 1024 + dir * 128 + pp] = (bf16_t)f2bf(xr); Uc[(row0 + n) * 1280 + 1024 + dir * 128 + 64 + pp] = (bf16_t)f2bf(xi);
            const float nr = Lr * xr - Li * xi + ar[q], ni = Lr * xi + Li * xr + ai[q]; xr = nr; xi = ni; } }
}
__device__ __forceinline__ void scan_phase(const S5In p, int l, const float* Xl, bf16_t* Uc, bf16_t* gst, const float* gdec, bf16_t* rst, const int wv) {
    const int tid = ltid(wv), G = lgdim(), blk = lbid();
    for (int base = blk; base < 256; base += G) {
        const int gi = base * 512 + tid, ri = tid < 256 ? base * 256 + tid : -1;
        bla_scan_pair(gi, ri, tid >= 384 ? base * 128 + (tid - 384) : -1, gst, gdec, rst, p, l, Xl, Uc);
    }
}

typedef const Params __attribute__((address_space(4)))* PP;
__device__ __forceinline__ PP fresh_params() {
    unsigned long long ka = (unsigned long long)__builtin_amdgcn_kernarg_segment_ptr();
    asm volatile("" : "+s"(ka));
    return (PP)ka;
}
#define WSP(T, off) ((T*)(pp->ws + (off)))
#define XB_TMO      128
#define XB_XCNT(j)  (256  + 64 * (j))
#define XB_XSUB(j)  (1280 + 64 * (j))
#define XB_XGEN(j)  (2304 + 64 * (j))
#define XB_TOP      3328
#define XB_TOPGEN   3392
#define XCD_BAR_WORDS 3456
#define XB_SPIN_CAP (1u << 18)
__device__ __forceinline__ unsigned xb_ld(unsigned* p)              { return __hip_atomic_load(p, __ATOMIC_RELAXED, __HIP_MEMORY_SCOPE_AGENT); }
__device__ __forceinline__ unsigned xb_add(unsigned* p, unsigned v) { return __hip_atomic_fetch_add(p, v, __ATOMIC_RELAXED, __HIP_MEMORY_SCOPE_AGENT); }
__device__ __forceinline__ unsigned xb_xcc_id() { return (unsigned)__builtin_amdgcn_s_getreg((3 << 11) | 20) & 0xFu; }
#define XB_SPIN(cond, bar) do { unsigned _sp = 0; while (cond) { __builtin_amdgcn_s_sleep(1); \
    if ((++_sp & 255u) == 0u) { if (xb_ld(&(bar)[XB_TMO])) break; if (_sp > XB_SPIN_CAP) { atomicAdd(&(bar)[XB_TMO], 1u); break; } } } } while (0)
__device__ __forceinline__ void xcd_barrier_complete(unsigned* bar, unsigned x, unsigned G, unsigned& nloc, unsigned& nx) {
    unsigned sum, cnt, mine, sp = 0u;
    for (;;) {
        sum = 0u; cnt = 0u; mine = 0u;
#pragma unroll
        for (unsigned j = 0; j < 16; ++j) { const unsigned c = xb_ld(&bar[XB_XCNT(j)]); sum += c; cnt += (c > 0u) ? 1u : 0u; mine = (j == x) ? c : mine; }
        if (sum == G) break;
        __builtin_amdgcn_s_sleep(1);
        if ((++sp & 255u) == 0u) { if (xb_ld(&bar[XB_TMO])) break; if (sp > XB_SPIN_CAP) { atomicAdd(&bar[XB_TMO], 1u); break; } }
    }
    nloc = mine > 0u ? mine : 1u; nx = cnt > 0u ? cnt : 1u;
}
__device__ __forceinline__ void grid_barrier(unsigned* bar, volatile LAS unsigned* st, const int wv) {
    asm volatile("s_waitcnt vmcnt(0) lgkmcnt(0)" ::: "memory");
    __syncthreads();
    if (ltid(wv) == 0) {
        const unsigned x = xb_xcc_id();
        __builtin_amdgcn_s_waitcnt(0);
        unsigned nloc = st[0], nx = st[1];
        if (nloc == 0u) { xcd_barrier_complete(bar, x, (unsigned)lgdim(), nloc, nx); st[0] = nloc; st[1] = nx; }
        const unsigned old = xb_add(&bar[XB_XSUB(x)], 1u);
        const unsigned gen = old / nloc;
        if (old + 1u == (gen + 1u) * nloc) {
            __builtin_amdgcn_fence(__ATOMIC_RELEASE, "agent");
            asm volatile("s_waitcnt vmcnt(0)" ::: "memory");
            const unsigned og = xb_add(&bar[XB_TOP], 1u);
            const unsigned tg = og / nx;
            if (og + 1u == (tg + 1u) * nx) xb_add(&bar[XB_TOPGEN], 1u);
            else XB_SPIN(xb_ld(&bar[XB_TOPGEN]) == tg, bar);
            __builtin_amdgcn_fence(__ATOMIC_ACQUIRE, "agent");
            xb_add(&bar[XB_XGEN(x)], 1u);
            asm volatile("s_waitcnt vmcnt(0)" ::: "memory");
        } else {
            XB_SPIN(xb_ld(&bar[XB_XGEN(x)]) == gen, bar);
            __builtin_amdgcn_fence(__ATOMIC_ACQUIRE, "agent");
            asm volatile("s_waitcnt vmcnt(0)" ::: "memory");
        }
    }
    __syncthreads();
}
#define GSYNC(i) do { PP pq = fresh_params(); grid_barrier((unsigned*)(pq->ws + WS_CTL), (volatile LAS unsigned*)(lds + 131072), wv); } while (0)

__global__ void __launch_bounds__(512, 2) fwd_megakernel(Params p_unused) {
    extern __shared__ __attribute__((aligned(16))) unsigned char lds_raw[];
    LAS unsigned char* lds = (LAS unsigned char*)lds_raw;
    const int wv = __builtin_amdgcn_readfirstlane((int)(threadIdx.x >> 6));
    if (threadIdx.x < 4) ((volatile LAS unsigned*)(lds + 131072))[threadIdx.x] = 0u;
    if (blockIdx.x == 0) { PP pz = fresh_params(); unsigned* bz = (unsigned*)(pz->ws + WS_CTL);
        for (int i = threadIdx.x; i < XCD_BAR_WORDS; i += 512) __hip_atomic_store(bz + i, 0u, __ATOMIC_RELAXED, __HIP_MEMORY_SCOPE_AGENT); }
    cg::this_grid().sync();
    if (threadIdx.x == 0) { PP pz = fresh_params(); (void)xb_add((unsigned*)(pz->ws + WS_CTL) + XB_XCNT(xb_xcc_id()), 1u); }

#pragma unroll 1
    for (int l = 0; l < DEPTH; ++l) {
#if !defined(NO_CONV)
        { PP pp = fresh_params(); conv_T(lds, pp->in[2] + (size_t)l * DM * 2832, DM, 2832, WSP(bf16_t, WS_WZ), 3072, MapZ(), wv); }
        { PP pp = fresh_params(); conv_T(lds, pp->in[18] + (size_t)l * DM * 3072, DM, 3072, WSP(bf16_t, WS_WG), 3072, MapId(), wv); }
        { PP pp = fresh_params(); conv_T(lds, pp->in[15] + (size_t)l * 256 * DM, 256, DM, WSP(bf16_t, WS_WA), DM, MapId(), wv); }
        { PP pp = fresh_params(); conv_T(lds, pp->in[16] + (size_t)l * 256 * 2048, 256, 2048, WSP(bf16_t, WS_WB), 2048, MapGLU(), wv); }
        { PP pp = fresh_params(); conv_T(lds, pp->in[17] + (size_t)l * 512 * DM, 512, DM, WSP(bf16_t, WS_WC), DM, MapId(), wv); }
        { PP pp = fresh_params(); conv_T(lds, pp->in[20] + (size_t)l * DM * DM, DM, DM, WSP(bf16_t, WS_WO), DM, MapId(), wv); }
        { PP pp = fresh_params(); conv_T(lds, pp->in[22] + (size_t)l * DM * DFF, DM, DFF, WSP(bf16_t, WS_W1), DFF, MapId(), wv); }
        { PP pp = fresh_params(); conv_T(lds, pp->in[23] + (size_t)l * DFF * DM, DFF, DM, WSP(bf16_t, WS_W2), DM, MapId(), wv); }
#endif
#if !defined(NO_PREP)
        { PP pp = fresh_params(); const S5In si{pp->in[4], pp->in[5], pp->in[6], pp->in[7], pp->in[8], pp->in[9], pp->in[10], pp->in[11]}; for (int u = lbid(); u < 256; u += lgdim()) s5_prep(lds, si, l, u, WSP(bf16_t, WS_T1), WSP(bf16_t, WS_T2), wv); }
#endif
        { PP pp = fresh_params(); rmsnorm_phase(l == 0 ? pp->in[0] : pp->out, nullptr, pp->in[1] + l * DM, WSP(bf16_t, WS_H), wv); }
        GSYNC(0);
        { PP pp = fresh_params(); pg8::OrderStd S; S.init(WSP(bf16_t, WS_H), DM, WSP(bf16_t, WS_WZ), DM, NTOK, 3072); pg8::EpiZ E{WSP(bf16_t, WS_Z), WSP(bf16_t, WS_UC)}; pg8::gemm_phase(lds, S, E, DM, DM, DM, wv); }
        GSYNC(1);
        { PP pp = fresh_params(); pg8::OrderBatch S; S.init(WSP(bf16_t, WS_UC), 1280, (size_t)1024 * 1280 * 2, WSP(bf16_t, WS_T1), 1024, (size_t)256 * 1024 * 2, 4, 1); pg8::EpiXloc E{WSP(float, WS_XL)}; pg8::gemm_phase(lds, S, E, 1024, 1280, 1024, wv); }
#if !defined(NO_BLA1)
        { PP pp = fresh_params(); Bla<64, false> PA{WSP(bf16_t, WS_Z) + ZR_OFF, nullptr, nullptr, nullptr, WSP(bf16_t, WS_RST), nullptr, pp->in[3] + l * 256, WSP(bf16_t, WS_RO), 256};
          bla_phase1<64, false>(lds, PA, wv); }
        { PP pp = fresh_params(); Bla<128, true> PC{WSP(bf16_t, WS_Z) + ZG_OFF, WSP(bf16_t, WS_Z) + ZL_OFF, pp->in[12] + (size_t)l * 2 * 16 * 256, pp->in[13] + l * 512, WSP(bf16_t, WS_GST), WSP(float, WS_GDEC), pp->in[14] + l * 512, WSP(bf16_t, WS_GO), 512};
          bla_phase1<128, true>(lds, PC, wv); }
#endif
        GSYNC(2);
#if !defined(NO_SCAN)
        { PP pp = fresh_params(); const S5In si{pp->in[4], pp->in[5], pp->in[6], pp->in[7], pp->in[8], pp->in[9], pp->in[10], pp->in[11]}; scan_phase(si, l, WSP(float, WS_XL), WSP(bf16_t, WS_UC), WSP(bf16_t, WS_GST), WSP(float, WS_GDEC), WSP(bf16_t, WS_RST), wv); }
#endif
        GSYNC(3);
        { PP pp = fresh_params(); pg8::OrderBatch S; S.init(WSP(bf16_t, WS_UC), 1280, (size_t)1024 * 1280 * 2, WSP(bf16_t, WS_T2), 1280, (size_t)1024 * 1280 * 2, 4, 4); pg8::EpiS5Y E{WSP(bf16_t, WS_Y)}; pg8::gemm_phase(lds, S, E, 1280, 1280, 1280, wv); }
#if !defined(NO_BLA2)
        { PP pp = fresh_params(); Bla<64, false> PA{WSP(bf16_t, WS_Z) + ZR_OFF, nullptr, nullptr, nullptr, WSP(bf16_t, WS_RST), nullptr, pp->in[3] + l * 256, WSP(bf16_t, WS_RO), 256};
          bla_phase2<64, false>(lds, PA, wv); }
        { PP pp = fresh_params(); Bla<128, true> PC{WSP(bf16_t, WS_Z) + ZG_OFF, WSP(bf16_t, WS_Z) + ZL_OFF, pp->in[12] + (size_t)l * 2 * 16 * 256, pp->in[13] + l * 512, WSP(bf16_t, WS_GST), WSP(float, WS_GDEC), pp->in[14] + l * 512, WSP(bf16_t, WS_GO), 512};
          bla_phase2<128, true>(lds, PC, wv); }
#endif
        GSYNC(4);
        { PP pp = fresh_params(); pg8::OrderStd S; S.init(WSP(bf16_t, WS_RO), 256, WSP(bf16_t, WS_WA), 256, NTOK, DM); pg8::EpiBf16<0> E{WSP(bf16_t, WS_Z), DM}; pg8::gemm_phase(lds, S, E, 256, 256, 256, wv); }
        { PP pp = fresh_params(); pg8::OrderStd S; S.init(WSP(bf16_t, WS_Y), 256, WSP(bf16_t, WS_WB), 256, NTOK, 2048); pg8::EpiGLU E{WSP(bf16_t, WS_Z) + (size_t)NTOK * DM}; pg8::gemm_phase(lds, S, E, 256, 256, 256, wv); }
        { PP pp = fresh_params(); pg8::OrderStd S; S.init(WSP(bf16_t, WS_GO), 512, WSP(bf16_t, WS_WC), 512, NTOK, DM); pg8::EpiBf16<0> E{WSP(bf16_t, WS_Z) + (size_t)2 * NTOK * DM, DM}; pg8::gemm_phase(lds, S, E, 512, 512, 512, wv); }
        GSYNC(5);
        { PP pp = fresh_params(); pg8::OrderMerge S; S.init(WSP(bf16_t, WS_H), DM, WSP(bf16_t, WS_WG), DM, NTOK); pg8::EpiMerge E{WSP(bf16_t, WS_Z), WSP(bf16_t, WS_GST), pp->in[19] + (size_t)l * 3072}; pg8::gemm_phase(lds, S, E, DM, DM, DM, wv); }
        GSYNC(6);
        { PP pp = fresh_params(); pg8::OrderStd S; S.init(WSP(bf16_t, WS_GST), DM, WSP(bf16_t, WS_WO), DM, NTOK, DM); pg8::EpiRes E{l == 0 ? pp->in[0] : pp->out, pp->out}; pg8::gemm_phase(lds, S, E, DM, DM, DM, wv); }
        GSYNC(7);
        { PP pp = fresh_params(); rmsnorm_phase(pp->out, nullptr, pp->in[21] + l * DM, WSP(bf16_t, WS_H), wv); }
        GSYNC(8);
        { PP pp = fresh_params(); pg8::OrderStd S; S.init(WSP(bf16_t, WS_H), DM, WSP(bf16_t, WS_W1), DM, NTOK, DFF); pg8::EpiBf16<1> E{WSP(bf16_t, WS_Z), DFF}; pg8::gemm_phase(lds, S, E, DM, DM, DM, wv); }
        GSYNC(9);
        { PP pp = fresh_params(); pg8::OrderStd S; S.init(WSP(bf16_t, WS_Z), DFF, WSP(bf16_t, WS_W2), DFF, NTOK, DM); pg8::EpiRes E{pp->out, pp->out}; pg8::gemm_phase(lds, S, E, DFF, DFF, DFF, wv); }
        GSYNC(10);
    }
    { PP pp = fresh_params(); final_norm_phase(pp->out, pp->in[24], wv); }
}

extern "C" void kernel_launch(void* const* d_in, const int* in_sizes, int n_in, void* d_out, int out_size, void* d_ws, size_t ws_size, hipStream_t stream) {
    static int grid_blocks = 0;
    if (grid_blocks == 0) {
        if (n_in != 25 || out_size != NTOK * DM || ws_size < WS_END) { fprintf(stderr, "kernel_launch: unexpected shapes (n_in %d out %d ws %zu need %zu)\n", n_in, out_size, ws_size, (size_t)WS_END); grid_blocks = -1; return; }
        int dev = 0, cus = 0, per_cu = 0;
        (void)hipGetDevice(&dev);
        (void)hipDeviceGetAttribute(&cus, hipDeviceAttributeMultiprocessorCount, dev);
        (void)hipFuncSetAttribute((const void*)fwd_megakernel, hipFuncAttributeMaxDynamicSharedMemorySize, LDS_BYTES);
        (void)hipOccupancyMaxActiveBlocksPerMultiprocessor(&per_cu, (const void*)fwd_megakernel, 512, LDS_BYTES);
        if (per_cu < 1) { fprintf(stderr, "kernel_launch: occupancy query says %d blocks per CU\n", per_cu); per_cu = 1; }
        (void)hipGetLastError();
        grid_blocks = cus * per_cu;
        if (grid_blocks > 256) grid_blocks = 256;
    }
    if (grid_blocks < 0) return;
    Params p{};
    for (int i = 0; i < 25; ++i) p.in[i] = (const float*)d_in[i];
    p.out = (float*)d_out; p.ws = (unsigned char*)d_ws;
    void* args[] = {&p};
    hipError_t e = hipLaunchCooperativeKernel((const void*)fwd_megakernel, dim3(grid_blocks), dim3(512), args, LDS_BYTES, stream);
    if (e != hipSuccess) fprintf(stderr, "cooperative launch failed: %s (grid %d)\n", hipGetErrorString(e), grid_blocks);
}
```

Baseline: 12.29 ms.

## Fuse RMSNorm into residual GEMM epilogues via per-row partial sum slots

The residual-add GEMM epilogues now also write the gamma-scaled, un-normalized bf16 activations and per-row partial sums of squares into slot buffers. A small phase reduces the slots to a per-row rsqrt, and the downstream GEMM epilogues (input projection, merge gate, FF1) multiply their accumulators by that row scale. This removes the separate full-tensor RMSNorm read/write passes, and the final norm reuses the slots as well. Some nontemporal loads are also switched to normal loads. It adds extra epilogue work and scale loads per tile, and it changes rounding because the bf16 activations are stored before scaling.

```diff
diff --git a/kernel.hip b/kernel.hip
--- a/kernel.hip
+++ b/kernel.hip
@@ -50,7 +50,11 @@
 constexpr size_t WS_RST = WS_GST + 134217728;
 constexpr size_t WS_GDEC = WS_RST + 67108864;
 constexpr size_t WS_CTL = WS_GDEC + 2097152;
-constexpr size_t WS_END = WS_CTL + 16384;
+constexpr size_t WS_SL1 = WS_CTL + 16384;
+constexpr size_t WS_SL2 = WS_SL1 + 4194304;
+constexpr size_t WS_RS1 = WS_SL2 + 4194304;
+constexpr size_t WS_RS2 = WS_RS1 + 262144;
+constexpr size_t WS_END = WS_RS2 + 262144;
 
 struct Params { const float* in[25]; float* out; unsigned char* ws; };
 struct S5In { const float *lam_re, *lam_im, *log_dt, *b_re, *b_im, *c_re, *c_im, *d; };
@@ -170,6 +174,10 @@
     }
     for (;;) {
         const bool has_next = S.next(ui + 1, nxt);
+        float rsv[8];
+        if constexpr (Epi::NEEDS_RS) { const int l3 = ltid(wv) & 15; const float* rp = E.rs + cur.pm * BM + wr * 64 + l3;
+#pragma unroll
+            for (int q8 = 0; q8 < 8; ++q8) rsv[q8] = rp[(q8 >> 2) * HALF + (q8 & 3) * 16]; }
         const char* nA = has_next ? S.a_ptr(nxt) : cA; const char* nB = has_next ? S.b_ptr(nxt) : cB;
         for (int t = 0; t < nt; t += 2) {
             const bool last = (t == nt - 2);
@@ -205,7 +213,7 @@
             }
         }
         if constexpr (ALIGN_EPI) { if (wr == 0) PG8_BAR; }
-        { const int l2 = ltid(wv) & 63; E(acc, cur, wr, wc, l2 & 15, l2 >> 4); }
+        { const int l2 = ltid(wv) & 63; E(acc, cur, wr, wc, l2 & 15, l2 >> 4, rsv); }
         if (!has_next) break;
 #pragma unroll
         for (int a = 0; a < 2; ++a)
@@ -236,15 +244,15 @@
 typedef const f32x4 (&AccRef)[2][2][4][2];
 
 struct EpiZ {
-    static constexpr bool PERM = true; bf16_t* z; bf16_t* uc;
-    __device__ __forceinline__ void operator()(AccRef acc, const Unit& u, int wr, int wc, int fr, int fq) const {
+    static constexpr bool PERM = true; static constexpr bool NEEDS_RS = true; bf16_t* z; bf16_t* uc; const float* rs;
+    __device__ __forceinline__ void operator()(AccRef acc, const Unit& u, int wr, int wc, int fr, int fq, const float (&rsv)[8]) const {
         const int row0 = u.pm * BM + wr * 64 + fr;
 #pragma unroll
         for (int ai = 0; ai < 2; ++ai)
 #pragma unroll
             for (int m = 0; m < 4; ++m) { const int r = row0 + ai * HALF + m * 16;
 #pragma unroll
-                for (int bj = 0; bj < 2; ++bj) { const f32x4 v0 = acc[ai][bj][m][0], v1 = acc[ai][bj][m][1];
+                for (int bj = 0; bj < 2; ++bj) { const f32x4 v0 = acc[ai][bj][m][0] * rsv[ai * 4 + m], v1 = acc[ai][bj][m][1] * rsv[ai * 4 + m];
                     u32x4 w; w.x = pk2(v0[0], v0[1]); w.y = pk2(v0[2], v0[3]); w.z = pk2(v1[0], v1[1]); w.w = pk2(v1[2], v1[3]);
                     const int c0 = u.pn * BM + bj * HALF + wc * 32 + 8 * fq;
                     if (u.pn == 4) { const int cc = c0 - C_SU, g = cc >> 4, c8 = cc & 15, b = r >> 12, t = r & 4095;
@@ -258,8 +266,8 @@
     }
 };
 struct EpiXloc {
-    static constexpr bool PERM = false; float* X;
-    __device__ __forceinline__ void operator()(AccRef acc, const Unit& u, int wr, int wc, int fr, int fq) const {
+    static constexpr bool PERM = false; static constexpr bool NEEDS_RS = false; float* X;
+    __device__ __forceinline__ void operator()(AccRef acc, const Unit& u, int wr, int wc, int fr, int fq, const float (&rsv)[8]) const {
         float* base = X + (size_t)u.bt * 1024 * 256; const int row0 = u.pm * BM + wr * 64 + fr, col0 = wc * 32 + 4 * fq;
 #pragma unroll
         for (int ai = 0; ai < 2; ++ai)
@@ -272,8 +280,8 @@
     }
 };
 struct EpiS5Y {
-    static constexpr bool PERM = true; bf16_t* Y;
-    __device__ __forceinline__ void operator()(AccRef acc, const Unit& u, int wr, int wc, int fr, int fq) const {
+    static constexpr bool PERM = true; static constexpr bool NEEDS_RS = false; bf16_t* Y;
+    __device__ __forceinline__ void operator()(AccRef acc, const Unit& u, int wr, int wc, int fr, int fq, const float (&rsv)[8]) const {
         const int row0 = u.pm * BM + wr * 64 + fr;
 #pragma unroll
         for (int ai = 0; ai < 2; ++ai)
@@ -289,8 +297,8 @@
     }
 };
 template <int ACT  > struct EpiBf16 {
-    static constexpr bool PERM = true; bf16_t* O; int ldc;
-    __device__ __forceinline__ void operator()(AccRef acc, const Unit& u, int wr, int wc, int fr, int fq) const {
+    static constexpr bool PERM = true; static constexpr bool NEEDS_RS = (ACT == 1); bf16_t* O; int ldc; const float* rs;
+    __device__ __forceinline__ void operator()(AccRef acc, const Unit& u, int wr, int wc, int fr, int fq, const float (&rsv)[8]) const {
         const int row0 = u.pm * BM + wr * 64 + fr, col0 = u.pn * BM + wc * 32 + 8 * fq;
 #pragma unroll
         for (int ai = 0; ai < 2; ++ai)
@@ -298,6 +306,7 @@
             for (int m = 0; m < 4; ++m) { bf16_t* rowp = O + (size_t)(row0 + ai * HALF + m * 16) * ldc + col0;
 #pragma unroll
                 for (int bj = 0; bj < 2; ++bj) { f32x4 v0 = acc[ai][bj][m][0], v1 = acc[ai][bj][m][1];
+                    if (ACT == 1) { v0 = v0 * rsv[ai * 4 + m]; v1 = v1 * rsv[ai * 4 + m]; }
                     if (ACT == 1) {
 #pragma unroll
                         for (int j = 0; j < 4; ++j) { const float a = __builtin_amdgcn_fmed3f(v0[j], 0.f, 3.0e38f), b = __builtin_amdgcn_fmed3f(v1[j], 0.f, 3.0e38f); v0[j] = a * a; v1[j] = b * b; } }
@@ -306,8 +315,8 @@
     }
 };
 struct EpiGLU {
-    static constexpr bool PERM = true; bf16_t* O;
-    __device__ __forceinline__ void operator()(AccRef acc, const Unit& u, int wr, int wc, int fr, int fq) const {
+    static constexpr bool PERM = true; static constexpr bool NEEDS_RS = false; bf16_t* O;
+    __device__ __forceinline__ void operator()(AccRef acc, const Unit& u, int wr, int wc, int fr, int fq, const float (&rsv)[8]) const {
         const int row0 = u.pm * BM + wr * 64 + fr, col0 = u.pn * HALF + wc * 32 + 8 * fq;
 #pragma unroll
         for (int ai = 0; ai < 2; ++ai)
@@ -321,8 +330,8 @@
     }
 };
 struct EpiMerge {
-    static constexpr bool PERM = true; const bf16_t* br; bf16_t* mg; const float* bias;
-    __device__ __forceinline__ void operator()(AccRef acc, const Unit& u, int wr, int wc, int fr, int fq) const {
+    static constexpr bool PERM = true; static constexpr bool NEEDS_RS = true; const bf16_t* br; bf16_t* mg; const float* bias; const float* rs;
+    __device__ __forceinline__ void operator()(AccRef acc, const Unit& u, int wr, int wc, int fr, int fq, const float (&rsv)[8]) const {
         const int seg = u.pn >> 2, j = u.pn & 3;
         const int row0 = u.pm * BM + wr * 64 + fr, ch0 = j * BM + wc * 32 + 8 * fq;
         const bf16_t* brs = br + (size_t)seg * NTOK * DM;
@@ -336,7 +345,7 @@
 #pragma unroll
             for (int m = 0; m < 4; ++m) { const size_t ro = (size_t)(row0 + ai * HALF + m * 16) * DM + ch0;
 #pragma unroll
-                for (int bj = 0; bj < 2; ++bj) { const f32x4 a0 = acc[ai][bj][m][0] + bv[bj][0], a1 = acc[ai][bj][m][1] + bv[bj][1];
+                for (int bj = 0; bj < 2; ++bj) { const f32x4 a0 = acc[ai][bj][m][0] * rsv[ai * 4 + m] + bv[bj][0], a1 = acc[ai][bj][m][1] * rsv[ai * 4 + m] + bv[bj][1];
                     const u32x4 bw = *(const u32x4*)(brs + ro + bj * HALF);
                     float r[8];
                     r[0] = bf2f(bw.x & 0xffffu) * sigmoidf_(a0[0]); r[1] = bf2f(bw.x >> 16) * sigmoidf_(a0[1]); r[2] = bf2f(bw.y & 0xffffu) * sigmoidf_(a0[2]); r[3] = bf2f(bw.y >> 16) * sigmoidf_(a0[3]);
@@ -348,18 +357,27 @@
                     *(u32x4*)(mg + ro + bj * HALF) = w; } }
     }
 };
-struct EpiRes {
-    static constexpr bool PERM = false; static constexpr int PMODE = 0; const float* Xin; float* X;
-    __device__ __forceinline__ void operator()(AccRef acc, const Unit& u, int wr, int wc, int fr, int fq) const {
-        const int row0 = u.pm * BM + wr * 64 + fr, col0 = u.pn * BM + wc * 32 + 4 * fq;
+struct EpiResNorm {
+    static constexpr bool PERM = true; static constexpr bool NEEDS_RS = false; static constexpr int PMODE = 1; const float* Xin; float* X; bf16_t* XG; const float* g; float* slots;
+    __device__ __forceinline__ void operator()(AccRef acc, const Unit& u, int wr, int wc, int fr, int fq, const float (&rsv)[8]) const {
+        const int row0 = u.pm * BM + wr * 64 + fr, col0 = u.pn * BM + wc * 32 + 8 * fq, lane = fq * 16 + fr;
+        f32x4 gv[2][2];
+#pragma unroll
+        for (int bj = 0; bj < 2; ++bj)
+#pragma unroll
+            for (int n = 0; n < 2; ++n) gv[bj][n] = XG ? *(const f32x4*)(g + col0 + bj * HALF + n * 4) : (f32x4){0.f, 0.f, 0.f, 0.f};
 #pragma unroll
         for (int ai = 0; ai < 2; ++ai)
 #pragma unroll
-            for (int m = 0; m < 4; ++m) { const size_t ro = (size_t)(row0 + ai * HALF + m * 16) * DM + col0;
-#pragma unroll
-                for (int bj = 0; bj < 2; ++bj)
-#pragma unroll
-                    for (int n = 0; n < 2; ++n) { *(f32x4*)(X + ro + bj * HALF + n * 16) = *(const f32x4*)(Xin + ro + bj * HALF + n * 16) + acc[ai][bj][m][n]; } }
+            for (int m = 0; m < 4; ++m) { const int r = row0 + ai * HALF + m * 16; const size_t ro = (size_t)r * DM + col0; float ss = 0.f;
+#pragma unroll
+                for (int bj = 0; bj < 2; ++bj) { const f32x4* qi = (const f32x4*)(Xin + ro + bj * HALF); f32x4* qo = (f32x4*)(X + ro + bj * HALF);
+                    const f32x4 v0 = qi[0] + acc[ai][bj][m][0], v1 = qi[1] + acc[ai][bj][m][1]; qo[0] = v0; qo[1] = v1;
+                    ss += (v0[0] * v0[0] + v0[1] * v0[1]) + (v0[2] * v0[2] + v0[3] * v0[3]) + (v1[0] * v1[0] + v1[1] * v1[1]) + (v1[2] * v1[2] + v1[3] * v1[3]);
+                    if (XG) { const f32x4 y0 = v0 * gv[bj][0], y1 = v1 * gv[bj][1]; u32x4 w; w.x = pk2(y0[0], y0[1]); w.y = pk2(y0[2], y0[3]); w.z = pk2(y1[0], y1[1]); w.w = pk2(y1[2], y1[3]);
+                        *(u32x4*)(XG + ro + bj * HALF) = w; } }
+                ss += shx(ss, 16, lane); ss += shx(ss, 32, lane);
+                if (fq == 0) slots[(size_t)r * 16 + u.pn * 4 + wc] = ss; }
     }
 };
 }
@@ -394,18 +412,35 @@
         for (int i = 0; i < 4; ++i) v[i] = nv[i];
     }
 }
-__device__ __forceinline__ void final_norm_phase(float* x, const float* g, const int wv) {
+__device__ __forceinline__ float slot_rs(const float* slots, int r) { const f32x4* p = (const f32x4*)(slots + (size_t)r * 16); const f32x4 a = p[0], b = p[1], c = p[2], d = p[3];
+    const float s = ((a[0] + a[1]) + (a[2] + a[3])) + ((b[0] + b[1]) + (b[2] + b[3])) + ((c[0] + c[1]) + (c[2] + c[3])) + ((d[0] + d[1]) + (d[2] + d[3]));
+    return __builtin_amdgcn_rsqf(s * (1.0f / DM) + EPS); }
+__device__ __forceinline__ void rs_phase(const float* slots, float* rs, const int wv) { for (int r = lbid() * 512 + ltid(wv); r < NTOK; r += lgdim() * 512) rs[r] = slot_rs(slots, r); }
+__device__ __forceinline__ void prep0_phase(const float* xin, const float* g, bf16_t* xg, float* rs, const int wv) {
     const int tid = ltid(wv), lane = tid & 63, wave = tid >> 6;
     f32x4 gv[4];
 #pragma unroll
     for (int i = 0; i < 4; ++i) gv[i] = *(const f32x4*)(g + i * 256 + lane * 4);
     for (int row = lbid() * 8 + wave; row < NTOK; row += lgdim() * 8) {
-        float* xr = x + (size_t)row * DM; f32x4 v[4]; float s = 0.f;
+        const float* xr = xin + (size_t)row * DM; f32x4 v[4]; float s = 0.f;
 #pragma unroll
         for (int i = 0; i < 4; ++i) { v[i] = *(const f32x4*)(xr + i * 256 + lane * 4); s += v[i][0] * v[i][0] + v[i][1] * v[i][1] + v[i][2] * v[i][2] + v[i][3] * v[i][3]; }
-        s = wave_sum(s, lane); const float rs = __builtin_amdgcn_rsqf(s * (1.0f / DM) + EPS);
-#pragma unroll
-        for (int i = 0; i < 4; ++i) *(f32x4*)(xr + i * 256 + lane * 4) = v[i] * rs * gv[i];
+        s = wave_sum(s, lane);
+        if (lane == 0) rs[row] = __builtin_amdgcn_rsqf(s * (1.0f / DM) + EPS);
+#pragma unroll
+        for (int i = 0; i < 4; ++i) { u32x2 w; w.x = pk2(v[i][0] * gv[i][0], v[i][1] * gv[i][1]); w.y = pk2(v[i][2] * gv[i][2], v[i][3] * gv[i][3]);
+            *(u32x2*)(xg + (size_t)row * DM + i * 256 + lane * 4) = w; }
+    }
+}
+__device__ __forceinline__ void final_norm_phase(float* x, const float* g, const float* slots, const int wv) {
+    const int tid = ltid(wv), lane = tid & 63, wave = tid >> 6;
+    f32x4 gv[4];
+#pragma unroll
+    for (int i = 0; i < 4; ++i) gv[i] = *(const f32x4*)(g + i * 256 + lane * 4);
+    for (int row = lbid() * 8 + wave; row < NTOK; row += lgdim() * 8) {
+        float* xr = x + (size_t)row * DM; const float rs = slot_rs(slots, row);
+#pragma unroll
+        for (int i = 0; i < 4; ++i) { const f32x4 v = *(const f32x4*)(xr + i * 256 + lane * 4); *(f32x4*)(xr + i * 256 + lane * 4) = v * rs * gv[i]; }
     }
 }
 
@@ -512,7 +547,7 @@
     constexpr int ROW = 128 + 2 * DV;
     const bf16_t* zr = P.z + ((size_t)((b * 64 + n) * 4 + h) * 64 + j) * ROW;
     R.k0 = *(const u32x2*)(zr + 64 + sg * 4); R.k1 = *(const u32x2*)(zr + 64 + 32 + sg * 4);
-    if (S2) { R.q0 = __builtin_nontemporal_load((const u32x2*)(zr + sg * 4)); R.q1 = __builtin_nontemporal_load((const u32x2*)(zr + 32 + sg * 4)); }
+    if (S2) { R.q0 = *(const u32x2*)(zr + sg * 4); R.q1 = *(const u32x2*)(zr + 32 + sg * 4); }
     constexpr int NV = DV / 8;
 #pragma unroll
     for (int q = 0; q < NV / 8; ++q) R.v[q] = *(const u32x4*)(zr + 128 + sg * NV + q * 8);
@@ -522,9 +557,9 @@
 #pragma unroll
         for (int dir = 0; dir < 2; ++dir) { const bf16_t* stb = P.st + ((size_t)((b * 4 + h) * 2 + dir) * 64 + n) * (DV * 64);
 #pragma unroll
-            for (int q = 0; q < DV / 64; ++q) { const int sgi = tid + 512 * q, e = sgi >> 3, d8 = (sgi & 7) * 8; R.st[dir][q] = __builtin_nontemporal_load((const u32x4*)(stb + e * 64 + d8)); } }
-#pragma unroll
-        for (int q = 0; q < NV / 8; ++q) R.og[q] = __builtin_nontemporal_load((const u32x4*)(zr + 128 + DV + sg * NV + q * 8));
+            for (int q = 0; q < DV / 64; ++q) { const int sgi = tid + 512 * q, e = sgi >> 3, d8 = (sgi & 7) * 8; R.st[dir][q] = *(const u32x4*)(stb + e * 64 + d8); } }
+#pragma unroll
+        for (int q = 0; q < NV / 8; ++q) R.og[q] = *(const u32x4*)(zr + 128 + DV + sg * NV + q * 8);
     }
 }
 template <int DV, bool GATED>
@@ -768,8 +803,8 @@
         u32x4 kw[8], rw[8]; f32x4 d0[8], d1[8];
 #pragma unroll
         for (int s = 0; s < 8; ++s) { const int stp = bt * 8 + s, n = gdir ? 63 - stp : stp, nr = rdir ? 63 - stp : stp;
-            kw[s] = __builtin_nontemporal_load((const u32x4*)(gbase + (size_t)n * 8192)); d0[s] = *(const f32x4*)(dbase + n * 64); d1[s] = *(const f32x4*)(dbase + n * 64 + 4);
-            rw[s] = hasr ? __builtin_nontemporal_load((const u32x4*)(rbase + (size_t)nr * 4096)) : (u32x4){0u, 0u, 0u, 0u}; }
+            kw[s] = *(const u32x4*)(gbase + (size_t)n * 8192); d0[s] = *(const f32x4*)(dbase + n * 64); d1[s] = *(const f32x4*)(dbase + n * 64 + 4);
+            rw[s] = hasr ? *(const u32x4*)(rbase + (size_t)nr * 4096) : (u32x4){0u, 0u, 0u, 0u}; }
         float ar[8], ai[8];
 #pragma unroll
         for (int s = 0; s < 8; ++s) { const int stp = bt * 8 + s, n5 = sdir ? 63 - stp : stp; ar[s] = hass ? Xl[(srow0 + n5) * 256 + sdir * 128 + spp] : 0.f; ai[s] = hass ? Xl[(srow0 + n5) * 256 + sdir * 128 + 64 + spp] : 0.f; }
@@ -898,9 +933,9 @@
 #if !defined(NO_PREP)
         { PP pp = fresh_params(); const S5In si{pp->in[4], pp->in[5], pp->in[6], pp->in[7], pp->in[8], pp->in[9], pp->in[10], pp->in[11]}; for (int u = lbid(); u < 256; u += lgdim()) s5_prep(lds, si, l, u, WSP(bf16_t, WS_T1), WSP(bf16_t, WS_T2), wv); }
 #endif
-        { PP pp = fresh_params(); rmsnorm_phase(l == 0 ? pp->in[0] : pp->out, nullptr, pp->in[1] + l * DM, WSP(bf16_t, WS_H), wv); }
+        { PP pp = fresh_params(); if (l == 0) prep0_phase(pp->in[0], pp->in[1], WSP(bf16_t, WS_H), WSP(float, WS_RS1), wv); else rs_phase(WSP(float, WS_SL1), WSP(float, WS_RS1), wv); }
         GSYNC(0);
-        { PP pp = fresh_params(); pg8::OrderStd S; S.init(WSP(bf16_t, WS_H), DM, WSP(bf16_t, WS_WZ), DM, NTOK, 3072); pg8::EpiZ E{WSP(bf16_t, WS_Z), WSP(bf16_t, WS_UC)}; pg8::gemm_phase(lds, S, E, DM, DM, DM, wv); }
+        { PP pp = fresh_params(); pg8::OrderStd S; S.init(WSP(bf16_t, WS_H), DM, WSP(bf16_t, WS_WZ), DM, NTOK, 3072); pg8::EpiZ E{WSP(bf16_t, WS_Z), WSP(bf16_t, WS_UC), WSP(float, WS_RS1)}; pg8::gemm_phase(lds, S, E, DM, DM, DM, wv); }
         GSYNC(1);
         { PP pp = fresh_params(); pg8::OrderBatch S; S.init(WSP(bf16_t, WS_UC), 1280, (size_t)1024 * 1280 * 2, WSP(bf16_t, WS_T1), 1024, (size_t)256 * 1024 * 2, 4, 1); pg8::EpiXloc E{WSP(float, WS_XL)}; pg8::gemm_phase(lds, S, E, 1024, 1280, 1024, wv); }
 #if !defined(NO_BLA1)
@@ -922,22 +957,22 @@
           bla_phase2<128, true>(lds, PC, wv); }
 #endif
         GSYNC(4);
-        { PP pp = fresh_params(); pg8::OrderStd S; S.init(WSP(bf16_t, WS_RO), 256, WSP(bf16_t, WS_WA), 256, NTOK, DM); pg8::EpiBf16<0> E{WSP(bf16_t, WS_Z), DM}; pg8::gemm_phase(lds, S, E, 256, 256, 256, wv); }
+        { PP pp = fresh_params(); pg8::OrderStd S; S.init(WSP(bf16_t, WS_RO), 256, WSP(bf16_t, WS_WA), 256, NTOK, DM); pg8::EpiBf16<0> E{WSP(bf16_t, WS_Z), DM, nullptr}; pg8::gemm_phase(lds, S, E, 256, 256, 256, wv); }
         { PP pp = fresh_params(); pg8::OrderStd S; S.init(WSP(bf16_t, WS_Y), 256, WSP(bf16_t, WS_WB), 256, NTOK, 2048); pg8::EpiGLU E{WSP(bf16_t, WS_Z) + (size_t)NTOK * DM}; pg8::gemm_phase(lds, S, E, 256, 256, 256, wv); }
-        { PP pp = fresh_params(); pg8::OrderStd S; S.init(WSP(bf16_t, WS_GO), 512, WSP(bf16_t, WS_WC), 512, NTOK, DM); pg8::EpiBf16<0> E{WSP(bf16_t, WS_Z) + (size_t)2 * NTOK * DM, DM}; pg8::gemm_phase(lds, S, E, 512, 512, 512, wv); }
+        { PP pp = fresh_params(); pg8::OrderStd S; S.init(WSP(bf16_t, WS_GO), 512, WSP(bf16_t, WS_WC), 512, NTOK, DM); pg8::EpiBf16<0> E{WSP(bf16_t, WS_Z) + (size_t)2 * NTOK * DM, DM, nullptr}; pg8::gemm_phase(lds, S, E, 512, 512, 512, wv); }
         GSYNC(5);
-        { PP pp = fresh_params(); pg8::OrderMerge S; S.init(WSP(bf16_t, WS_H), DM, WSP(bf16_t, WS_WG), DM, NTOK); pg8::EpiMerge E{WSP(bf16_t, WS_Z), WSP(bf16_t, WS_GST), pp->in[19] + (size_t)l * 3072}; pg8::gemm_phase(lds, S, E, DM, DM, DM, wv); }
+        { PP pp = fresh_params(); pg8::OrderMerge S; S.init(WSP(bf16_t, WS_H), DM, WSP(bf16_t, WS_WG), DM, NTOK); pg8::EpiMerge E{WSP(bf16_t, WS_Z), WSP(bf16_t, WS_GST), pp->in[19] + (size_t)l * 3072, WSP(float, WS_RS1)}; pg8::gemm_phase(lds, S, E, DM, DM, DM, wv); }
         GSYNC(6);
-        { PP pp = fresh_params(); pg8::OrderStd S; S.init(WSP(bf16_t, WS_GST), DM, WSP(bf16_t, WS_WO), DM, NTOK, DM); pg8::EpiRes E{l == 0 ? pp->in[0] : pp->out, pp->out}; pg8::gemm_phase(lds, S, E, DM, DM, DM, wv); }
+        { PP pp = fresh_params(); pg8::OrderStd S; S.init(WSP(bf16_t, WS_GST), DM, WSP(bf16_t, WS_WO), DM, NTOK, DM); pg8::EpiResNorm E{l == 0 ? pp->in[0] : pp->out, pp->out, WSP(bf16_t, WS_H), pp->in[21] + l * DM, WSP(float, WS_SL2)}; pg8::gemm_phase(lds, S, E, DM, DM, DM, wv); }
         GSYNC(7);
-        { PP pp = fresh_params(); rmsnorm_phase(pp->out, nullptr, pp->in[21] + l * DM, WSP(bf16_t, WS_H), wv); }
+        { PP pp = fresh_params(); rs_phase(WSP(float, WS_SL2), WSP(float, WS_RS2), wv); }
         GSYNC(8);
-        { PP pp = fresh_params(); pg8::OrderStd S; S.init(WSP(bf16_t, WS_H), DM, WSP(bf16_t, WS_W1), DM, NTOK, DFF); pg8::EpiBf16<1> E{WSP(bf16_t, WS_Z), DFF}; pg8::gemm_phase(lds, S, E, DM, DM, DM, wv); }
+        { PP pp = fresh_params(); pg8::OrderStd S; S.init(WSP(bf16_t, WS_H), DM, WSP(bf16_t, WS_W1), DM, NTOK, DFF); pg8::EpiBf16<1> E{WSP(bf16_t, WS_Z), DFF, WSP(float, WS_RS2)}; pg8::gemm_phase(lds, S, E, DM, DM, DM, wv); }
         GSYNC(9);
-        { PP pp = fresh_params(); pg8::OrderStd S; S.init(WSP(bf16_t, WS_Z), DFF, WSP(bf16_t, WS_W2), DFF, NTOK, DM); pg8::EpiRes E{pp->out, pp->out}; pg8::gemm_phase(lds, S, E, DFF, DFF, DFF, wv); }
+        { PP pp = fresh_params(); pg8::OrderStd S; S.init(WSP(bf16_t, WS_Z), DFF, WSP(bf16_t, WS_W2), DFF, NTOK, DM); pg8::EpiResNorm E{pp->out, pp->out, l + 1 < DEPTH ? WSP(bf16_t, WS_H) : nullptr, pp->in[1] + (l + 1 < DEPTH ? (l + 1) * DM : 0), WSP(float, WS_SL1)}; pg8::gemm_phase(lds, S, E, DFF, DFF, DFF, wv); }
         GSYNC(10);
     }
-    { PP pp = fresh_params(); final_norm_phase(pp->out, pp->in[24], wv); }
+    { PP pp = fresh_params(); final_norm_phase(pp->out, pp->in[24], WSP(float, WS_SL1), wv); }
 }
 
 extern "C" void kernel_launch(void* const* d_in, const int* in_sizes, int n_in, void* d_out, int out_size, void* d_ws, size_t ws_size, hipStream_t stream) {
```

After: 12.13 ms, median of 2. No clear change (-1.3%).
